# Optimization experiments

Hardware: AMD Instinct MI355X
Metric: run time of the kernel (lower is better)

## Reference

```python
"""One inference step of a 2-layer hybrid recurrent decoder trunk, run for a prompt group and a sample group that share the same weights.

Layer 0 (even): one combined input projection feeds two parallel head groups, a gated DeltaNet (8 heads, dk=dv=128) and an RG-LRU (width 1024, 8 diagonal blocks). Each group has its own width-4 causal depthwise conv. Their outputs are concatenated and sent through one output projection.
Layer 1 (odd): a chunkwise-parallel mLSTM (8 heads, dk=128, dv=256) with exponential input gate, sigmoid forget gate and running-max stabiliser.
Every layer: x <- LN(alpha*x + mixer(x)); x <- LN(alpha*x + sqReLU-MLP(x)); x <- x + sigmoid(x Wg) * (p[layer] Wp).

Inputs
  x_prompt (BATCH, SEQ, D), x_sample (DEC_BATCH, DEC_SEQ, D)
  p_prompt (DEPTH, BATCH, SEQ, 256), p_sample (DEPTH, DEC_BATCH, DEC_SEQ, 256)
  state_conv    (N_EVEN, DEC_BATCH, 3, 4096)      last 3 pre-conv rows [q|k|v|lru_x]
  state_delta   (N_EVEN, DEC_BATCH, 8, 128, 128)  gated-delta matrix state S (dk x dv)
  state_lru     (N_EVEN, DEC_BATCH, 1024)         RG-LRU hidden state
  state_mlstm_c (N_ODD, DEC_BATCH, 8, 256, 128)   stabilised mLSTM matrix memory C~ (dv x dk)
  state_mlstm_n (N_ODD, DEC_BATCH, 8, 128)        stabilised normaliser n~
  state_mlstm_m (N_ODD, DEC_BATCH, 8)             running-max stabiliser m
  followed by the weights.

Output tuple
  (y_prompt (BATCH,SEQ,D), y_sample (DEC_BATCH,DEC_SEQ,D),
   conv_p, delta_p, lru_p, mlstm_c_p, mlstm_n_p, mlstm_m_p   [leading dims N_*, BATCH],
   conv_s, delta_s, lru_s, mlstm_c_s, mlstm_n_s, mlstm_m_s   [leading dims N_*, DEC_BATCH])
  Each element has the layout of the matching state_* input.
"""
import math
import jax, jax.numpy as jnp
from jax import lax

D_MODEL = 2048
BATCH = 4
SEQ = 2048
DEPTH = 2
DEC_BATCH = 128
DEC_SEQ = 4

N_EVEN = (DEPTH + 1) // 2
N_ODD = DEPTH // 2
PLE_DIM = 256
D_FF = 4 * D_MODEL
CONV_W = 4
CHUNK = 64
LN_EPS = 1e-5
RMS_EPS = 1e-6
DN_ALPHA = (2 * DEPTH) ** 0.25
DN_BETA = (8 * DEPTH) ** -0.25

A_HEADS = D_MODEL // 256
A_DK = 128
A_DV = 128
A_QK = A_HEADS * A_DK
A_V = A_HEADS * A_DV
LRU_W = D_MODEL // 2
B_BLOCKS = 8
B_BW = LRU_W // B_BLOCKS
LRU_C = 8.0
CONV_CH = 2 * A_QK + A_V + LRU_W
PROJ_E = CONV_CH + A_V + LRU_W + 2 * A_HEADS
MIX_E = A_V + LRU_W
C_HEADS = D_MODEL // 256
C_DK = 128
C_DV = 256
C_QK = C_HEADS * C_DK
C_V = C_HEADS * C_DV
PROJ_O = 2 * C_QK + 2 * C_V + 2 * C_HEADS


F32 = jnp.float32


def layer_norm(x, g, b):
    xf = x.astype(F32)
    mu = jnp.mean(xf, -1, keepdims=True)
    var = jnp.mean(jnp.square(xf - mu), -1, keepdims=True)
    return ((xf - mu) * lax.rsqrt(var + LN_EPS) * g.astype(F32) + b.astype(F32)).astype(x.dtype)


def rms_norm(x, w):
    xf = x.astype(F32)
    return xf * lax.rsqrt(jnp.mean(xf * xf, -1, keepdims=True) + RMS_EPS) * w.astype(F32)


def l2_normalize(x):
    xf = x.astype(F32)
    return xf * lax.rsqrt(jnp.sum(xf * xf, -1, keepdims=True) + 1e-6)


def causal_conv(u, buf, w, b):
    T = u.shape[1]
    full = jnp.concatenate([buf.astype(u.dtype), u], axis=1)
    out = sum(full[:, j:j + T] * w[j] for j in range(CONV_W)) + b
    return out, full[:, T:]


def to_chunks(x, L):
    B, T, H = x.shape[:3]
    x = x.reshape((B, T // L, L, H) + x.shape[3:])
    return jnp.moveaxis(x, (1, 3), (0, 2))


def from_chunks(x):
    x = jnp.moveaxis(x, (0, 2), (1, 3))
    B, NC, L, H = x.shape[:4]
    return x.reshape((B, NC * L, H) + x.shape[4:])


def gated_delta_rule(q, k, v, g, beta, s0, L):
    """S_t = exp(g_t) S_{t-1} (I - beta_t k_t k_t^T) + beta_t k_t v_t^T ; o_t = S_t^T q_t.
    Computed exactly per token in chunks of L (WY form). q,k (B,T,H,DK); v (B,T,H,DV); g,beta (B,T,H); s0 (B,H,DK,DV)."""
    qc, kc, vc = (to_chunks(t.astype(F32), L) for t in (q, k, v))
    gc = jnp.cumsum(to_chunks(g.astype(F32), L), axis=-1)
    bc = to_chunks(beta.astype(F32), L)
    idx = jnp.arange(L)
    tril = idx[:, None] >= idx[None, :]
    decay = jnp.exp(jnp.where(tril, gc[..., :, None] - gc[..., None, :], -jnp.inf))
    kb = kc * bc[..., None]
    m_strict = jnp.where(idx[:, None] > idx[None, :],
                         jnp.einsum('nbhid,nbhjd->nbhij', kb, kc) * decay, 0.0)
    eye = jnp.eye(L, dtype=F32)
    t_inv = lax.linalg.triangular_solve(eye + m_strict, jnp.broadcast_to(eye, m_strict.shape),
                                        left_side=True, lower=True)
    u = jnp.einsum('nbhij,nbhjd->nbhid', t_inv, vc * bc[..., None])
    w = jnp.einsum('nbhij,nbhjd->nbhid', t_inv, kb * jnp.exp(gc)[..., None])
    qk = jnp.einsum('nbhid,nbhjd->nbhij', qc, kc) * decay

    def step(s, xs):
        q_i, k_i, u_i, w_i, qk_i, g_i = xs
        v_new = u_i - jnp.einsum('bhik,bhkv->bhiv', w_i, s)
        o = (jnp.einsum('bhik,bhkv->bhiv', q_i * jnp.exp(g_i)[..., None], s)
             + jnp.einsum('bhij,bhjv->bhiv', qk_i, v_new))
        g_last = g_i[..., -1:]
        s = (s * jnp.exp(g_last)[..., None]
             + jnp.einsum('bhik,bhiv->bhkv', k_i * jnp.exp(g_last - g_i)[..., None], v_new))
        return s, o

    s_fin, o = lax.scan(step, s0.astype(F32), (qc, kc, u, w, qk, gc))
    return from_chunks(o), s_fin


def rg_lru(x, r_pre, i_pre, lam, h0):
    """h_t = a_t h_{t-1} + sqrt(1-a_t^2) (i_t x_t), a_t = sigmoid(lam)^(c r_t). x (B,T,W), h0 (B,W)."""
    log_a = -LRU_C * jax.nn.sigmoid(r_pre.astype(F32)) * jax.nn.softplus(-lam.astype(F32))
    a = jnp.exp(log_a)
    bx = jnp.sqrt(-jnp.expm1(2.0 * log_a)) * jax.nn.sigmoid(i_pre.astype(F32)) * x.astype(F32)
    bx = bx.at[:, 0].add(a[:, 0] * h0.astype(F32))

    def combine(left, right):
        a1, b1 = left
        a2, b2 = right
        return a1 * a2, a2 * b1 + b2

    _, h = lax.associative_scan(combine, (a, bx), axis=1)
    return h, h[:, -1]


def mlstm_chunked(q, k, v, ig, fg, c0, n0, m0, L):
    """C_t = f_t C_{t-1} + i_t v_t k_t^T, n_t = f_t n_{t-1} + i_t k_t, h~_t = C_t q_t / max(|n_t.q_t|, 1),
    f = sigmoid(fg), i = exp(ig). State is stored stabilised: C = C~ exp(m), n = n~ exp(m).
    q,k (B,T,H,DK) (k pre-scaled); v (B,T,H,DV); ig,fg (B,T,H); c0 (B,H,DV,DK); n0 (B,H,DK); m0 (B,H)."""
    qc, kc, vc = (to_chunks(t.astype(F32), L) for t in (q, k, v))
    igc = to_chunks(ig.astype(F32), L)
    bcum = jnp.cumsum(jax.nn.log_sigmoid(to_chunks(fg.astype(F32), L)), axis=-1)
    idx = jnp.arange(L)
    tril = idx[:, None] >= idx[None, :]
    d_intra = jnp.where(tril, bcum[..., :, None] - bcum[..., None, :] + igc[..., None, :], -jnp.inf)
    g_end = bcum[..., -1:] - bcum + igc
    qk = jnp.einsum('nbhtk,nbhsk->nbhts', qc, kc)

    def step(carry, xs):
        c, n, m = carry
        q_i, k_i, v_i, b_i, d_i, ge_i, qk_i = xs
        inter = b_i + m[..., None]
        m_t = jnp.maximum(inter, jnp.max(d_i, -1))
        e = jnp.exp(inter - m_t)
        s = qk_i * jnp.exp(d_i - m_t[..., None])
        num = (e[..., None] * jnp.einsum('bhtk,bhvk->bhtv', q_i, c)
               + jnp.einsum('bhts,bhsv->bhtv', s, v_i))
        den = e * jnp.einsum('bhtk,bhk->bht', q_i, n) + jnp.sum(s, -1)
        h = num / jnp.maximum(jnp.abs(den), jnp.exp(-m_t))[..., None]
        b_last = b_i[..., -1]
        m_new = jnp.maximum(b_last + m, jnp.max(ge_i, -1))
        sc = jnp.exp(b_last + m - m_new)
        w_s = jnp.exp(ge_i - m_new[..., None])
        c = sc[..., None, None] * c + jnp.einsum('bhs,bhsv,bhsk->bhvk', w_s, v_i, k_i)
        n = sc[..., None] * n + jnp.einsum('bhs,bhsk->bhk', w_s, k_i)
        return (c, n, m_new), h

    (c, n, m), h = lax.scan(step, (c0.astype(F32), n0.astype(F32), m0.astype(F32)),
                            (qc, kc, vc, bcum, d_intra, g_end, qk))
    return from_chunks(h), c, n, m


def delta_lru_mixer(x, conv_buf, s_delta, h_lru, w_in, w_conv, b_conv, a_log, dt_bias, norm_w,
                    w_r, b_r, w_i, b_i, lam, w_out, L):
    B, T, _ = x.shape
    proj = x @ w_in
    s1 = CONV_CH
    s2 = s1 + A_V
    s3 = s2 + LRU_W
    s4 = s3 + A_HEADS
    conv_in, z, gate, a_pre, b_pre = jnp.split(proj, [s1, s2, s3, s4], axis=-1)
    conv_out, conv_new = causal_conv(conv_in, conv_buf, w_conv, b_conv)
    q, k, v, xr = jnp.split(conv_out, [A_QK, 2 * A_QK, 2 * A_QK + A_V], axis=-1)
    q = l2_normalize(jax.nn.silu(q).reshape(B, T, A_HEADS, A_DK)) * (A_DK ** -0.5)
    k = l2_normalize(jax.nn.silu(k).reshape(B, T, A_HEADS, A_DK))
    v = jax.nn.silu(v).reshape(B, T, A_HEADS, A_DV)
    g = -jnp.exp(a_log.astype(F32)) * jax.nn.softplus(a_pre.astype(F32) + dt_bias.astype(F32))
    beta = jax.nn.sigmoid(b_pre.astype(F32))
    o, s_new = gated_delta_rule(q, k, v, g, beta, s_delta, L)
    y_a = (rms_norm(o, norm_w) * jax.nn.silu(z.reshape(B, T, A_HEADS, A_DV).astype(F32))).reshape(B, T, A_V)
    xb = xr.reshape(B, T, B_BLOCKS, B_BW)
    r_pre = jnp.einsum('btnc,ncd->btnd', xb, w_r).reshape(B, T, LRU_W) + b_r
    i_pre = jnp.einsum('btnc,ncd->btnd', xb, w_i).reshape(B, T, LRU_W) + b_i
    h, h_last = rg_lru(xr, r_pre, i_pre, lam, h_lru)
    y_b = h * jax.nn.gelu(gate.astype(F32))
    y = jnp.concatenate([y_a, y_b], axis=-1).astype(x.dtype) @ w_out
    return y, conv_new, s_new, h_last


def mlstm_mixer(x, c0, n0, m0, w_in, b_ig, b_fg, norm_w, w_out, L):
    B, T, _ = x.shape
    proj = x @ w_in
    cuts = [C_QK, 2 * C_QK, 2 * C_QK + C_V, 2 * C_QK + 2 * C_V, 2 * C_QK + 2 * C_V + C_HEADS]
    q, k, v, o_pre, ig, fg = jnp.split(proj, cuts, axis=-1)
    q = q.reshape(B, T, C_HEADS, C_DK)
    k = k.reshape(B, T, C_HEADS, C_DK) * (C_DK ** -0.5)
    v = v.reshape(B, T, C_HEADS, C_DV)
    ig = ig.astype(F32) + b_ig.astype(F32)
    fg = fg.astype(F32) + b_fg.astype(F32)
    h, c, n, m = mlstm_chunked(q, k, v, ig, fg, c0, n0, m0, L)
    y = rms_norm(h, norm_w.reshape(C_HEADS, C_DV)) * jax.nn.sigmoid(o_pre.reshape(B, T, C_HEADS, C_DV).astype(F32))
    y = y.reshape(B, T, C_V).astype(x.dtype) @ w_out
    return y, c, n, m


def run_trunk(x, p, conv, delta, lru, mc, mn, mm, W):
    T = x.shape[1]
    L = math.gcd(T, CHUNK)
    conv_o, delta_o, lru_o, mc_o, mn_o, mm_o = [], [], [], [], [], []
    for layer in range(DEPTH):
        j = layer // 2
        if layer % 2 == 0:
            mix, cb, sd, hl = delta_lru_mixer(
                x, conv[j], delta[j], lru[j], W['w_in_e'][j], W['w_conv_e'][j], W['b_conv_e'][j],
                W['a_log_e'][j], W['dt_bias_e'][j], W['delta_norm_e'][j], W['lru_wr_e'][j],
                W['lru_br_e'][j], W['lru_wi_e'][j], W['lru_bi_e'][j], W['lru_lambda_e'][j],
                W['w_out_e'][j], L)
            conv_o.append(cb)
            delta_o.append(sd)
            lru_o.append(hl)
        else:
            mix, c, n, m = mlstm_mixer(
                x, mc[j], mn[j], mm[j], W['w_in_o'][j], W['b_ig_o'][j], W['b_fg_o'][j],
                W['mlstm_norm_o'][j], W['w_out_o'][j], L)
            mc_o.append(c)
            mn_o.append(n)
            mm_o.append(m)
        h = layer_norm(DN_ALPHA * x + mix.astype(x.dtype), W['ln1_g'][layer], W['ln1_b'][layer])
        ff = jnp.square(jax.nn.relu(h @ W['w_up'][layer])) @ W['w_down'][layer]
        h = layer_norm(DN_ALPHA * h + ff, W['ln2_g'][layer], W['ln2_b'][layer])
        gate = jax.nn.sigmoid((h @ W['w_ple_gate'][layer]).astype(F32))
        x = (h.astype(F32) + gate * (p[layer] @ W['w_ple'][layer]).astype(F32)).astype(x.dtype)
    return (x, jnp.stack(conv_o), jnp.stack(delta_o), jnp.stack(lru_o),
            jnp.stack(mc_o), jnp.stack(mn_o), jnp.stack(mm_o))


def setup_inputs(seed: int = 0) -> dict:
    key = jax.random.key(seed)
    ks = iter(jax.random.split(key, 48))

    def nrm(shape, scale):
        return jax.random.normal(next(ks), shape, F32) * scale

    def unif(shape, lo, hi):
        return jax.random.uniform(next(ks), shape, F32, lo, hi)

    d = {}
    d['x_prompt'] = nrm((BATCH, SEQ, D_MODEL), 1.0)
    d['x_sample'] = nrm((DEC_BATCH, DEC_SEQ, D_MODEL), 1.0)
    d['p_prompt'] = nrm((DEPTH, BATCH, SEQ, PLE_DIM), 1.0)
    d['p_sample'] = nrm((DEPTH, DEC_BATCH, DEC_SEQ, PLE_DIM), 1.0)
    d['state_conv'] = nrm((N_EVEN, DEC_BATCH, CONV_W - 1, CONV_CH), 1.0)
    d['state_delta'] = nrm((N_EVEN, DEC_BATCH, A_HEADS, A_DK, A_DV), 0.3)
    d['state_lru'] = nrm((N_EVEN, DEC_BATCH, LRU_W), 0.5)
    d['state_mlstm_c'] = nrm((N_ODD, DEC_BATCH, C_HEADS, C_DV, C_DK), 0.3)
    d['state_mlstm_n'] = nrm((N_ODD, DEC_BATCH, C_HEADS, C_DK), 0.3)
    d['state_mlstm_m'] = unif((N_ODD, DEC_BATCH, C_HEADS), 0.0, 2.0)
    d['w_in_e'] = nrm((N_EVEN, D_MODEL, PROJ_E), D_MODEL ** -0.5)
    d['w_conv_e'] = nrm((N_EVEN, CONV_W, CONV_CH), CONV_W ** -0.5)
    d['b_conv_e'] = nrm((N_EVEN, CONV_CH), 0.01)
    d['a_log_e'] = jnp.log(unif((N_EVEN, A_HEADS), 1.0, 16.0))
    dt = jnp.exp(unif((N_EVEN, A_HEADS), math.log(1e-3), math.log(1e-1)))
    d['dt_bias_e'] = dt + jnp.log(-jnp.expm1(-dt))
    d['delta_norm_e'] = 1.0 + nrm((N_EVEN, A_DV), 0.02)
    d['lru_wr_e'] = nrm((N_EVEN, B_BLOCKS, B_BW, B_BW), B_BW ** -0.5)
    d['lru_br_e'] = nrm((N_EVEN, LRU_W), 0.01)
    d['lru_wi_e'] = nrm((N_EVEN, B_BLOCKS, B_BW, B_BW), B_BW ** -0.5)
    d['lru_bi_e'] = nrm((N_EVEN, LRU_W), 0.01)
    u = unif((N_EVEN, LRU_W), 0.9, 0.999) ** (1.0 / LRU_C)
    d['lru_lambda_e'] = jnp.log(u) - jnp.log1p(-u)
    d['w_out_e'] = nrm((N_EVEN, MIX_E, D_MODEL), MIX_E ** -0.5 * DN_BETA)
    d['w_in_o'] = nrm((N_ODD, D_MODEL, PROJ_O), D_MODEL ** -0.5)
    d['b_ig_o'] = nrm((N_ODD, C_HEADS), 0.1)
    d['b_fg_o'] = jnp.linspace(3.0, 6.0, C_HEADS, dtype=F32)[None, :] + nrm((N_ODD, C_HEADS), 0.1)
    d['mlstm_norm_o'] = 1.0 + nrm((N_ODD, C_V), 0.02)
    d['w_out_o'] = nrm((N_ODD, C_V, D_MODEL), C_V ** -0.5 * DN_BETA)
    d['ln1_g'] = 1.0 + nrm((DEPTH, D_MODEL), 0.02)
    d['ln1_b'] = nrm((DEPTH, D_MODEL), 0.02)
    d['ln2_g'] = 1.0 + nrm((DEPTH, D_MODEL), 0.02)
    d['ln2_b'] = nrm((DEPTH, D_MODEL), 0.02)
    d['w_up'] = nrm((DEPTH, D_MODEL, D_FF), D_MODEL ** -0.5)
    d['w_down'] = nrm((DEPTH, D_FF, D_MODEL), D_FF ** -0.5 * DN_BETA)
    d['w_ple'] = nrm((DEPTH, PLE_DIM, D_MODEL), PLE_DIM ** -0.5 * 0.5)
    d['w_ple_gate'] = nrm((DEPTH, D_MODEL, D_MODEL), D_MODEL ** -0.5)
    return d


def reference(x_prompt, x_sample, p_prompt, p_sample, state_conv, state_delta, state_lru,
              state_mlstm_c, state_mlstm_n, state_mlstm_m, w_in_e, w_conv_e, b_conv_e, a_log_e,
              dt_bias_e, delta_norm_e, lru_wr_e, lru_br_e, lru_wi_e, lru_bi_e, lru_lambda_e, w_out_e,
              w_in_o, b_ig_o, b_fg_o, mlstm_norm_o, w_out_o, ln1_g, ln1_b, ln2_g, ln2_b, w_up, w_down,
              w_ple, w_ple_gate):
    W = dict(w_in_e=w_in_e, w_conv_e=w_conv_e, b_conv_e=b_conv_e, a_log_e=a_log_e,
             dt_bias_e=dt_bias_e, delta_norm_e=delta_norm_e, lru_wr_e=lru_wr_e, lru_br_e=lru_br_e,
             lru_wi_e=lru_wi_e, lru_bi_e=lru_bi_e, lru_lambda_e=lru_lambda_e, w_out_e=w_out_e,
             w_in_o=w_in_o, b_ig_o=b_ig_o, b_fg_o=b_fg_o, mlstm_norm_o=mlstm_norm_o, w_out_o=w_out_o,
             ln1_g=ln1_g, ln1_b=ln1_b, ln2_g=ln2_g, ln2_b=ln2_b, w_up=w_up, w_down=w_down,
             w_ple=w_ple, w_ple_gate=w_ple_gate)
    bp = x_prompt.shape[0]
    z_conv = jnp.zeros((N_EVEN, bp, CONV_W - 1, CONV_CH), x_prompt.dtype)
    z_delta = jnp.zeros((N_EVEN, bp, A_HEADS, A_DK, A_DV), F32)
    z_lru = jnp.zeros((N_EVEN, bp, LRU_W), F32)
    z_c = jnp.zeros((N_ODD, bp, C_HEADS, C_DV, C_DK), F32)
    z_n = jnp.zeros((N_ODD, bp, C_HEADS, C_DK), F32)
    z_m = jnp.zeros((N_ODD, bp, C_HEADS), F32)
    y_prompt, conv_p, delta_p, lru_p, mc_p, mn_p, mm_p = run_trunk(
        x_prompt, p_prompt, z_conv, z_delta, z_lru, z_c, z_n, z_m, W)
    y_sample, conv_s, delta_s, lru_s, mc_s, mn_s, mm_s = run_trunk(
        x_sample, p_sample, state_conv, state_delta, state_lru,
        state_mlstm_c, state_mlstm_n, state_mlstm_m, W)
    return (y_prompt, y_sample, conv_p, delta_p, lru_p, mc_p, mn_p, mm_p,
            conv_s, delta_s, lru_s, mc_s, mn_s, mm_s)
```

## Files before the change

### kernel.hip

```cpp
#include <hip/hip_runtime.h>
#include <hip/hip_cooperative_groups.h>
#include <cstdio>
#include <cstdint>
namespace cg = cooperative_groups;

#ifndef PROBE_MASK
#define PROBE_MASK 0
#endif
#define PROBE_P (-1)
#define PROBE_SUB 0
#ifndef MK_N_LAUNCHES
#define MK_N_LAUNCHES 1
#endif

namespace pg8 {
#define PG8_LAS __attribute__((address_space(3)))
typedef unsigned short bf16_t;
typedef short bf16x8 __attribute__((ext_vector_type(8)));
typedef float f32x4 __attribute__((ext_vector_type(4)));
typedef unsigned u32x4 __attribute__((ext_vector_type(4)));
constexpr int BM = 256, BK = 64, HALF = 128, HTB = HALF * BK * 2, STAGE_BYTES = 8 * HTB, NXCD = 8, WGM = 8;

__host__ __device__ __forceinline__ int lds_byte(int r, int c) { const int st = (r >> 4) * 2 + (c >> 5), rr = r & 15, cc = c & 31, ob = rr * 64 + cc * 2; return st * 1024 + (ob ^ (((ob >> 9) & 1) << 5)); }
__host__ __device__ __forceinline__ void stage_rc(int b, int& R, int& C) { const int st = b / 1024, sb = b % 1024, swz = sb ^ (((sb >> 9) & 1) << 5); R = (st >> 1) * 16 + swz / 64; C = (st & 1) * 32 + (swz % 64) / 2; }
__host__ __device__ __forceinline__ int perm32(int rho) { const int n = rho >> 4, i = rho & 15; return 8 * (i >> 2) + 4 * n + (i & 3); }

struct Unit { int pm, pn, kt0, nkt, dst; };
struct Gemm { const bf16_t* A; const bf16_t* Bt; int M, N, K; };

struct StaticOrder {
    int nM, nN, nwg, G, c, T;
    __host__ __device__ void init(int M, int N, int K, int G_, int c_) { nM = M / BM; nN = N / BM; nwg = nM * nN; G = G_; c = c_; T = K / BK; }
    __host__ __device__ bool next(int i, Unit& u) const {
        const long L = (long)i * G + c; if (L >= nwg) return false;
        int wgid = (int)L; { const int q = nwg / NXCD, r = nwg % NXCD, xcd = wgid % NXCD, off = wgid / NXCD; wgid = (xcd < r ? xcd * (q + 1) : r * (q + 1) + (xcd - r) * q) + off; }
        const int nig = WGM * nN, gid = wgid / nig, fm = gid * WGM, gsz = (nM - fm) < WGM ? (nM - fm) : WGM;
        u.pm = fm + ((wgid % nig) % gsz); u.pn = (wgid % nig) / gsz; u.kt0 = 0; u.nkt = T; u.dst = 0; return true;
    }
    __device__ __forceinline__ void a_ready(const Unit&) const {}
    __device__ __forceinline__ void done(const Unit&) const {}
};
struct StreamK {
    int nN, T, P, ntot, c;
    __host__ __device__ void init(int M, int N, int K, int G, int c_) { nN = N / BM; T = K / BK; ntot = (M / BM) * nN * T; P = (((ntot + G - 1) / G) + 1) & ~1; c = c_; }
    __host__ __device__ bool next(int i, Unit& u) const {
        int s = c * P; const int e = (s + P < ntot) ? s + P : ntot;
        for (int k = 0; ; ++k) { if (s >= e) return false; const int tile = s / T, kt0 = s - tile * T; const int n = (T - kt0 < e - s) ? T - kt0 : e - s;
            if (k == i) { u.pm = tile / nN; u.pn = tile - u.pm * nN; u.kt0 = kt0; u.nkt = n; u.dst = kt0 ? 1 : 0; return true; }
            s += n; }
    }
    __device__ __forceinline__ void a_ready(const Unit&) const {}
    __device__ __forceinline__ void done(const Unit&) const {}
};
struct MainSplit {
    int T, c;
    __host__ __device__ void init(int K, int c_) { T = K / BK; c = c_; }
    __host__ __device__ bool next(int i, Unit& u) const {
        if (i == 0) { u.pm = c >> 3; u.pn = c & 7; u.kt0 = 0; u.nkt = T; u.dst = 0; return true; }
        if (i == 1) { const int lt = c >> 4, j = c & 15; u.pm = 32 + (lt >> 3); u.pn = lt & 7; u.nkt = T >> 4; u.kt0 = j * u.nkt; u.dst = 1 + j; return true; }
        return false;
    }
    __device__ __forceinline__ void a_ready(const Unit&) const {}
    __device__ __forceinline__ void done(const Unit&) const {}
};
__host__ __device__ __forceinline__ bool split_tile(int tile, int T, int P) { return (tile * T) / P != ((tile + 1) * T - 1) / P; }

__device__ __forceinline__ unsigned cvt_pk_bf16(float lo, float hi) { unsigned r; asm volatile("v_cvt_pk_bf16_f32 %0, %1, %2" : "=v"(r) : "v"(lo), "v"(hi)); return r; }

__device__ __forceinline__ float pg_bflo(unsigned w) { return __builtin_bit_cast(float, w << 16); }
__device__ __forceinline__ float pg_bfhi(unsigned w) { return __builtin_bit_cast(float, w & 0xffff0000u); }
__device__ __forceinline__ void store_chunk(const f32x4 (&acc)[2][2][4][2], const Unit& u, float* C1, int ldc, int wr, int wc, int fr, int fq) {
    const int row0 = u.pm * BM + wr * 64 + fr, col0 = u.pn * BM + wc * 32 + 8 * fq; float* Cb = C1 + ((long)(u.dst - 1) * 512 - 8192) * (long)ldc;
#pragma unroll
    for (int ai = 0; ai < 2; ++ai)
#pragma unroll
        for (int m = 0; m < 4; ++m) { float* rowp = Cb + (size_t)(row0 + ai * HALF + m * 16) * ldc + col0;
#pragma unroll
            for (int bj = 0; bj < 2; ++bj) { *(f32x4*)(rowp + bj * HALF) = acc[ai][bj][m][0]; *(f32x4*)(rowp + bj * HALF + 4) = acc[ai][bj][m][1]; } }
}
struct EpiLnStat {
    static constexpr bool PERM = true, AFTER_DRAIN = false;
    bf16_t* VB; float* ST; const bf16_t* resid; float* C1; int ldc; int mrows; float alpha;
    __device__ __forceinline__ void operator()(const f32x4 (&acc)[2][2][4][2], const Unit& u, int wr, int wc, int fr, int fq) const {
        if (u.dst) { store_chunk(acc, u, C1, ldc, wr, wc, fr, fq); return; }
        const int row0 = u.pm * BM + wr * 64 + fr, col0 = u.pn * BM + wc * 32 + 8 * fq;
        u32x4 rq[2];
#pragma unroll
        for (int bj = 0; bj < 2; ++bj) rq[bj] = *(const u32x4*)(resid + (size_t)(row0) * ldc + col0 + bj * HALF);
#pragma unroll
        for (int idx = 0; idx < 8; ++idx) { const int ai = idx >> 2, m = idx & 3; const int row = row0 + ai * HALF + m * 16; float s = 0.f, ss = 0.f;
                u32x4 rc[2] = {rq[0], rq[1]};
                if (idx + 1 < 8) { const int nrow = row0 + ((idx + 1) >> 2) * HALF + ((idx + 1) & 3) * 16;
#pragma unroll
                    for (int bj = 0; bj < 2; ++bj) rq[bj] = *(const u32x4*)(resid + (size_t)nrow * ldc + col0 + bj * HALF); }
#pragma unroll
                for (int bj = 0; bj < 2; ++bj) { const size_t off = (size_t)row * ldc + col0 + bj * HALF; const u32x4 r = rc[bj];
                    f32x4 v0 = acc[ai][bj][m][0], v1 = acc[ai][bj][m][1];
                    v0[0] += alpha * pg_bflo(r.x); v0[1] += alpha * pg_bfhi(r.x); v0[2] += alpha * pg_bflo(r.y); v0[3] += alpha * pg_bfhi(r.y);
                    v1[0] += alpha * pg_bflo(r.z); v1[1] += alpha * pg_bfhi(r.z); v1[2] += alpha * pg_bflo(r.w); v1[3] += alpha * pg_bfhi(r.w);
                    s += ((v0[0] + v0[1]) + (v0[2] + v0[3])) + ((v1[0] + v1[1]) + (v1[2] + v1[3]));
                    ss += ((v0[0] * v0[0] + v0[1] * v0[1]) + (v0[2] * v0[2] + v0[3] * v0[3])) + ((v1[0] * v1[0] + v1[1] * v1[1]) + (v1[2] * v1[2] + v1[3] * v1[3]));
                    u32x4 w; w.x = cvt_pk_bf16(v0[0], v0[1]); w.y = cvt_pk_bf16(v0[2], v0[3]); w.z = cvt_pk_bf16(v1[0], v1[1]); w.w = cvt_pk_bf16(v1[2], v1[3]);
                    *(u32x4*)(VB + off) = w; }
                s += __shfl_xor(s, 16); s += __shfl_xor(s, 32); ss += __shfl_xor(ss, 16); ss += __shfl_xor(ss, 32);
                if (fq == 0) { float* sp = ST + (((size_t)u.pn * mrows + row) * 4 + wc) * 2; sp[0] = s; sp[1] = ss; } }
    }
};
struct EpiCombine {
    static constexpr bool PERM = true, AFTER_DRAIN = false;
    const bf16_t* h2; const bf16_t* pw; bf16_t* xb; float* outf; float* C1; int ldc;
    __device__ __forceinline__ void operator()(const f32x4 (&acc)[2][2][4][2], const Unit& u, int wr, int wc, int fr, int fq) const {
        if (u.dst) { store_chunk(acc, u, C1, ldc, wr, wc, fr, fq); return; }
        const int row0 = u.pm * BM + wr * 64 + fr, col0 = u.pn * BM + wc * 32 + 8 * fq;
        u32x4 hq[2], pq[2];
#pragma unroll
        for (int bj = 0; bj < 2; ++bj) { const size_t o0 = (size_t)row0 * ldc + col0 + bj * HALF; hq[bj] = *(const u32x4*)(h2 + o0); pq[bj] = *(const u32x4*)(pw + o0); }
#pragma unroll
        for (int idx = 0; idx < 8; ++idx) { const int ai = idx >> 2, m = idx & 3; const int row = row0 + ai * HALF + m * 16;
                u32x4 hc[2] = {hq[0], hq[1]}, pc[2] = {pq[0], pq[1]};
                if (idx + 1 < 8) { const int nrow = row0 + ((idx + 1) >> 2) * HALF + ((idx + 1) & 3) * 16;
#pragma unroll
                    for (int bj = 0; bj < 2; ++bj) { const size_t on = (size_t)nrow * ldc + col0 + bj * HALF; hq[bj] = *(const u32x4*)(h2 + on); pq[bj] = *(const u32x4*)(pw + on); } }
#pragma unroll
                for (int bj = 0; bj < 2; ++bj) { const size_t off = (size_t)row * ldc + col0 + bj * HALF; const u32x4 hh = hc[bj], pp = pc[bj];
                    const f32x4 a0 = acc[ai][bj][m][0], a1 = acc[ai][bj][m][1]; f32x4 o0, o1;
                    o0[0] = pg_bflo(hh.x) + pg_bflo(pp.x) / (1.f + __expf(-a0[0])); o0[1] = pg_bfhi(hh.x) + pg_bfhi(pp.x) / (1.f + __expf(-a0[1]));
                    o0[2] = pg_bflo(hh.y) + pg_bflo(pp.y) / (1.f + __expf(-a0[2])); o0[3] = pg_bfhi(hh.y) + pg_bfhi(pp.y) / (1.f + __expf(-a0[3]));
                    o1[0] = pg_bflo(hh.z) + pg_bflo(pp.z) / (1.f + __expf(-a1[0])); o1[1] = pg_bfhi(hh.z) + pg_bfhi(pp.z) / (1.f + __expf(-a1[1]));
                    o1[2] = pg_bflo(hh.w) + pg_bflo(pp.w) / (1.f + __expf(-a1[2])); o1[3] = pg_bfhi(hh.w) + pg_bfhi(pp.w) / (1.f + __expf(-a1[3]));
                    u32x4 w; w.x = cvt_pk_bf16(o0[0], o0[1]); w.y = cvt_pk_bf16(o0[2], o0[3]); w.z = cvt_pk_bf16(o1[0], o1[1]); w.w = cvt_pk_bf16(o1[2], o1[3]);
                    *(u32x4*)(xb + off) = w;
                    if (outf) { *(f32x4*)(outf + off) = o0; *(f32x4*)(outf + off + 4) = o1; } } }
    }
};
template <int ACT> struct EpiBf16 {
    static constexpr bool PERM = true, AFTER_DRAIN = false;
    bf16_t* O; int ldc; float* gates; int gate_pn;
    __device__ __forceinline__ void operator()(const f32x4 (&acc)[2][2][4][2], const Unit& u, int wr, int wc, int fr, int fq) const {
        const int row0 = u.pm * BM + wr * 64 + fr; const int col0 = u.pn * BM + wc * 32 + 8 * fq;
        const bool gt = (gates != nullptr) && (u.pn == gate_pn) && (wc == 0) && (fq < 2);
#pragma unroll
        for (int ai = 0; ai < 2; ++ai)
#pragma unroll
            for (int m = 0; m < 4; ++m) { const int row = row0 + ai * HALF + m * 16; bf16_t* rowp = O + (size_t)row * ldc + col0;
#pragma unroll
                for (int bj = 0; bj < 2; ++bj) { f32x4 v0 = acc[ai][bj][m][0], v1 = acc[ai][bj][m][1];
                    if (ACT == 1) {
#pragma unroll
                        for (int j = 0; j < 4; ++j) { const float a = fmaxf(v0[j], 0.f), b = fmaxf(v1[j], 0.f); v0[j] = a * a; v1[j] = b * b; } }
                    u32x4 w; w.x = cvt_pk_bf16(v0[0], v0[1]); w.y = cvt_pk_bf16(v0[2], v0[3]); w.z = cvt_pk_bf16(v1[0], v1[1]); w.w = cvt_pk_bf16(v1[2], v1[3]);
                    *(u32x4*)(rowp + bj * HALF) = w; }
                if (gt) { float* gp = gates + (size_t)row * 16 + 8 * fq; *(f32x4*)gp = acc[ai][0][m][0]; *(f32x4*)(gp + 4) = acc[ai][0][m][1]; } }
    }
};

template <class Epi, class Sched, bool ALIGN_EPI = false, bool SP2 = false>
__device__ __forceinline__ void gemm_phase(PG8_LAS unsigned char* lds, const Gemm g, const Sched& S, const Epi& E, const int tid) {
    const int wid = __builtin_amdgcn_readfirstlane(tid >> 6), lane = tid & 63, wr = wid >> 2, wc = wid & 3, fr = lane & 15, fq = lane >> 4;
    const int K = g.K;
    unsigned voffA[2], voffB[2];
#pragma unroll
    for (int i = 0; i < 2; ++i) { int R, C; stage_rc(tid * 16 + i * 8192, R, C); const int Rb = Epi::PERM ? ((R & ~31) + perm32(R & 31)) : R;
        voffA[i] = (unsigned)(R * K + C) * 2u; voffB[i] = (unsigned)(Rb * K + C) * 2u; }
    const size_t kstep = (size_t)(BK * 2);
    const size_t hstep = (size_t)HALF * K * 2;
    const size_t tstep = 2 * hstep;
    const unsigned ldsw = (unsigned)wid * 1024u;
    const int aoff = lds_byte(wr * 64 + fr, fq * 8), boff = lds_byte(wc * 32 + fr, fq * 8);
#define PG8_SA(b, h) (((b) * 2 + (h)) * HTB)
#define PG8_SB(b, h) ((4 + (b) * 2 + (h)) * HTB)
#define PG8_STAGE(bufoff, gbase, voff) do { _Pragma("unroll") for (int _i = 0; _i < 2; ++_i) \
        __builtin_amdgcn_global_load_lds((const unsigned*)((const char*)(gbase) + (voff)[_i]), (PG8_LAS unsigned*)(lds + (bufoff) + ldsw + _i * 8192), 16, 0, 0); } while (0)
#define PG8_LDA(dst, b, h) do { _Pragma("unroll") for (int m = 0; m < 4; ++m) _Pragma("unroll") for (int k = 0; k < 2; ++k) dst[m][k] = *(const PG8_LAS bf16x8*)(lds + PG8_SA(b, h) + aoff + m * 2048 + k * 1024); } while (0)
#define PG8_LDB(dst, b, h) do { _Pragma("unroll") for (int n = 0; n < 2; ++n) _Pragma("unroll") for (int k = 0; k < 2; ++k) dst[n][k] = *(const PG8_LAS bf16x8*)(lds + PG8_SB(b, h) + boff + n * 2048 + k * 1024); } while (0)
#define PG8_MMA(ai, bj, At, Bt) do { __builtin_amdgcn_s_setprio(1); _Pragma("unroll") for (int m = 0; m < 4; ++m) _Pragma("unroll") for (int n = 0; n < 2; ++n) _Pragma("unroll") for (int k = 0; k < 2; ++k) \
        acc[ai][bj][m][n] = __builtin_amdgcn_mfma_f32_16x16x32_bf16(Bt[n][k], At[m][k], acc[ai][bj][m][n], 0, 0, 0); __builtin_amdgcn_s_setprio(0); } while (0)
#define PG8_WAIT_V(n) asm volatile("s_waitcnt vmcnt(" #n ")" ::: "memory")
#define PG8_WAIT_L(n) asm volatile("s_waitcnt lgkmcnt(" #n ")" ::: "memory")
#define PG8_BAR __builtin_amdgcn_s_barrier()
#define PG8_SCHED __builtin_amdgcn_sched_barrier(0)
    Unit cur, nxt; int ui = 0;
    if (!S.next(0, cur)) return;
    f32x4 acc[2][2][4][2];
#pragma unroll
    for (int a = 0; a < 2; ++a)
#pragma unroll
        for (int b = 0; b < 2; ++b)
#pragma unroll
            for (int m = 0; m < 4; ++m)
#pragma unroll
                for (int n = 0; n < 2; ++n) acc[a][b][m][n] = (f32x4){0.f, 0.f, 0.f, 0.f};
    bf16x8 At[4][2], B0[2][2], B1[2][2];
    const char* cA = (const char*)g.A + (size_t)cur.pm * tstep + (size_t)cur.kt0 * kstep; const char* cB = (const char*)g.Bt + (size_t)cur.pn * tstep + (size_t)cur.kt0 * kstep;
    S.a_ready(cur);
    if constexpr (SP2) {
        PG8_STAGE(PG8_SB(0, 0), cB, voffB); PG8_STAGE(PG8_SB(0, 1), cB + hstep, voffB); PG8_STAGE(PG8_SA(0, 0), cA, voffA); PG8_STAGE(PG8_SA(0, 1), cA + hstep, voffA);
        if (wr == 1) PG8_BAR;
        PG8_WAIT_V(2); PG8_BAR;
        PG8_STAGE(PG8_SB(1, 0), cB + kstep, voffB); PG8_STAGE(PG8_SA(1, 0), cA + kstep, voffA); PG8_STAGE(PG8_SB(1, 1), cB + hstep + kstep, voffB);
        PG8_WAIT_V(6); PG8_BAR;
    } else {
        PG8_STAGE(PG8_SB(0, 0), cB, voffB); PG8_STAGE(PG8_SA(0, 0), cA, voffA); PG8_STAGE(PG8_SB(0, 1), cB + hstep, voffB); PG8_STAGE(PG8_SA(0, 1), cA + hstep, voffA);
        if (wr == 1) PG8_BAR;
        PG8_WAIT_V(4); PG8_BAR;
        PG8_STAGE(PG8_SB(1, 0), cB + kstep, voffB); PG8_STAGE(PG8_SA(1, 0), cA + kstep, voffA); PG8_STAGE(PG8_SB(1, 1), cB + hstep + kstep, voffB);
        PG8_WAIT_V(6); PG8_BAR;
    }
    for (;;) {
        const bool has_next = S.next(ui + 1, nxt);
        const char* nA = has_next ? (const char*)g.A + (size_t)nxt.pm * tstep + (size_t)nxt.kt0 * kstep : cA; const char* nB = has_next ? (const char*)g.Bt + (size_t)nxt.pn * tstep + (size_t)nxt.kt0 * kstep : cB;
        const int nt = cur.nkt;
        for (int t = 0; t < nt; t += 2) {
            const bool last = (t == nt - 2);
            const char* a1 = cA + (size_t)(t + 1) * kstep;
            const char* a2 = last ? nA : cA + (size_t)(t + 2) * kstep; const char* b2 = last ? nB : cB + (size_t)(t + 2) * kstep;
            const char* a3 = a2 + kstep; const char* b3 = b2 + kstep;
            if (last && has_next) S.a_ready(nxt);
            if constexpr (SP2) {
            PG8_LDB(B0, 0, 0); PG8_LDB(B1, 0, 1); PG8_SCHED; PG8_LDA(At, 0, 0); PG8_STAGE(PG8_SA(1, 1), a1 + hstep, voffA);
            PG8_WAIT_V(8); PG8_WAIT_L(0); PG8_BAR; PG8_MMA(0, 0, At, B0); PG8_MMA(0, 1, At, B1); PG8_BAR; PG8_SCHED;
            PG8_LDA(At, 0, 1); PG8_STAGE(PG8_SB(0, 0), b2, voffB); PG8_STAGE(PG8_SB(0, 1), b2 + hstep, voffB); PG8_STAGE(PG8_SA(0, 0), a2, voffA);
            PG8_WAIT_V(8); PG8_WAIT_L(0); PG8_BAR; PG8_MMA(1, 0, At, B0); PG8_MMA(1, 1, At, B1); PG8_BAR; PG8_SCHED;
            PG8_LDB(B0, 1, 0); PG8_LDB(B1, 1, 1); PG8_SCHED; PG8_LDA(At, 1, 0); PG8_STAGE(PG8_SA(0, 1), a2 + hstep, voffA);
            PG8_WAIT_V(8); PG8_WAIT_L(0); PG8_BAR; PG8_MMA(0, 0, At, B0); PG8_MMA(0, 1, At, B1); PG8_BAR; PG8_SCHED;
            PG8_LDA(At, 1, 1); PG8_STAGE(PG8_SB(1, 0), b3, voffB); PG8_STAGE(PG8_SB(1, 1), b3 + hstep, voffB); PG8_STAGE(PG8_SA(1, 0), a3, voffA);
            PG8_WAIT_V(8); PG8_WAIT_L(0); PG8_BAR; PG8_MMA(1, 0, At, B0); PG8_MMA(1, 1, At, B1); PG8_BAR; PG8_SCHED;
            } else {
            PG8_LDB(B0, 0, 0); PG8_SCHED; PG8_LDA(At, 0, 0); PG8_STAGE(PG8_SA(1, 1), a1 + hstep, voffA);
            PG8_WAIT_L(8); PG8_BAR; PG8_WAIT_L(0); PG8_MMA(0, 0, At, B0); PG8_BAR; PG8_SCHED;
            PG8_LDB(B1, 0, 1); PG8_STAGE(PG8_SB(0, 0), b2, voffB);
            PG8_BAR; PG8_WAIT_L(0); PG8_MMA(0, 1, At, B1); PG8_BAR;
            PG8_LDA(At, 0, 1); PG8_STAGE(PG8_SA(0, 0), a2, voffA);
            PG8_BAR; PG8_WAIT_L(0); PG8_MMA(1, 0, At, B0); PG8_BAR; PG8_SCHED;
            PG8_STAGE(PG8_SB(0, 1), b2 + hstep, voffB);
            PG8_WAIT_V(6); PG8_BAR; PG8_MMA(1, 1, At, B1); PG8_BAR;
            PG8_LDB(B0, 1, 0); PG8_SCHED; PG8_LDA(At, 1, 0); PG8_STAGE(PG8_SA(0, 1), a2 + hstep, voffA);
            PG8_WAIT_L(8); PG8_BAR; PG8_WAIT_L(0); PG8_MMA(0, 0, At, B0); PG8_BAR; PG8_SCHED;
            PG8_LDB(B1, 1, 1); PG8_STAGE(PG8_SB(1, 0), b3, voffB);
            PG8_BAR; PG8_WAIT_L(0); PG8_MMA(0, 1, At, B1); PG8_BAR;
            PG8_LDA(At, 1, 1); PG8_STAGE(PG8_SA(1, 0), a3, voffA);
            PG8_BAR; PG8_WAIT_L(0); PG8_MMA(1, 0, At, B0); PG8_BAR; PG8_SCHED;
            PG8_STAGE(PG8_SB(1, 1), b3 + hstep, voffB);
            PG8_WAIT_V(6); PG8_BAR; PG8_MMA(1, 1, At, B1); PG8_BAR;
            }
        }
        if constexpr (ALIGN_EPI) { if (wr == 0) PG8_BAR; }
        E(acc, cur, wr, wc, fr, fq); S.done(cur);
        if (!has_next) break;
#pragma unroll
        for (int a = 0; a < 2; ++a)
#pragma unroll
            for (int b = 0; b < 2; ++b)
#pragma unroll
                for (int m = 0; m < 4; ++m)
#pragma unroll
                    for (int n = 0; n < 2; ++n) acc[a][b][m][n] = (f32x4){0.f, 0.f, 0.f, 0.f};
        cur = nxt; cA = nA; cB = nB; ++ui;
        if constexpr (ALIGN_EPI) { if (wr == 1) PG8_BAR; }
    }
    PG8_WAIT_V(0);
    if constexpr (!ALIGN_EPI) { if (wr == 0) PG8_BAR; }
    PG8_BAR;
#undef PG8_SA
#undef PG8_SB
#undef PG8_STAGE
#undef PG8_LDA
#undef PG8_LDB
#undef PG8_MMA
#undef PG8_WAIT_V
#undef PG8_WAIT_L
#undef PG8_BAR
#undef PG8_SCHED
}
}

constexpr int NWAVES = 8, NTHR = 512;
constexpr int D = 2048, FF = 8192, PLE = 256;
constexpr int TP = 2048, BP = 4, TS = 4, BS = 128;
constexpr int MP = BP * TP, MS = BS * TS, M = MP + MS;
constexpr int NPROJ = 6160, NPROJ_PAD = 6400;
constexpr int NH = 8;
constexpr float LN_EPS = 1e-5f, RMS_EPS = 1e-6f;
constexpr float DN_ALPHA = 1.41421356237f;

constexpr size_t MiB = 1u << 20;
constexpr size_t WS_CTL = 0;
constexpr size_t WS_WINE = 1 * MiB;
constexpr size_t WS_WOUTE = WS_WINE + 25 * MiB;
constexpr size_t WS_WINO = WS_WOUTE + 8 * MiB;
constexpr size_t WS_WOUTO = WS_WINO + 25 * MiB;
constexpr size_t WS_WUP = WS_WOUTO + 8 * MiB;
constexpr size_t WS_WDOWN = WS_WUP + 64 * MiB;
constexpr size_t WS_WPLE = WS_WDOWN + 64 * MiB;
constexpr size_t WS_WGATE = WS_WPLE + 2 * MiB;
constexpr size_t WS_XB = WS_WGATE + 16 * MiB;
constexpr size_t WS_MIX = WS_XB + 34 * MiB;
constexpr size_t WS_H = WS_MIX + 34 * MiB;
constexpr size_t WS_H2 = WS_H + 34 * MiB;
constexpr size_t WS_PW = WS_H2 + 34 * MiB;
constexpr size_t WS_PB = WS_PW + 34 * MiB;
constexpr size_t WS_GATES = WS_PB + 9 * MiB;
constexpr size_t WS_PROJ = WS_GATES + 1 * MiB;
constexpr size_t WS_PART0 = WS_PROJ + 136 * MiB;
constexpr size_t WS_PART1 = WS_PART0 + 68 * MiB;
constexpr size_t WS_LRUW = WS_PART1 + 68 * MiB;
constexpr size_t WS_END = WS_LRUW + 1 * MiB;
constexpr size_t WS_DG = WS_PART0;
constexpr size_t WS_DB = WS_PART0 + 32 * MiB;
constexpr size_t WS_DS = WS_PART0 + 64 * MiB;
constexpr size_t WS_DQ = WS_PART0 + 96 * MiB;
constexpr size_t WS_DO = WS_PART0 + 112 * MiB;
constexpr size_t WS_DD = WS_PART0 + 128 * MiB;
constexpr size_t WS_DF = WS_PART0 + 129 * MiB;
constexpr size_t WS_MC = WS_PART0;
constexpr size_t WS_MN = WS_PART0 + 64 * MiB;
constexpr size_t WS_MM = WS_PART0 + 65 * MiB;
constexpr size_t WS_LRU_HL = WS_H;
constexpr size_t WS_LRU_P = WS_H + 16 * MiB;
constexpr size_t WS_LRU_END = WS_H + 32 * MiB;

constexpr size_t O_Y = 0;
constexpr size_t O_CONVP = (size_t)M * D;
constexpr size_t O_DELTAP = O_CONVP + (size_t)BP * 3 * 4096;
constexpr size_t O_LRUP = O_DELTAP + (size_t)BP * 8 * 128 * 128;
constexpr size_t O_MCP = O_LRUP + (size_t)BP * 1024;
constexpr size_t O_MNP = O_MCP + (size_t)BP * 8 * 256 * 128;
constexpr size_t O_MMP = O_MNP + (size_t)BP * 8 * 128;
constexpr size_t O_CONVS = O_MMP + (size_t)BP * 8;
constexpr size_t O_DELTAS = O_CONVS + (size_t)BS * 3 * 4096;
constexpr size_t O_LRUS = O_DELTAS + (size_t)BS * 8 * 128 * 128;
constexpr size_t O_MCS = O_LRUS + (size_t)BS * 1024;
constexpr size_t O_MNS = O_MCS + (size_t)BS * 8 * 256 * 128;
constexpr size_t O_MMS = O_MNS + (size_t)BS * 8 * 128;
constexpr size_t O_END = O_MMS + (size_t)BS * 8;

constexpr int LDS_BYTES = 147456;
constexpr int LDS_CTL_OFF = 131072;

#define LAS __attribute__((address_space(3)))
typedef unsigned short bf16;
typedef unsigned v4u __attribute__((ext_vector_type(4)));
typedef unsigned v2u __attribute__((ext_vector_type(2)));
typedef float f32x4 __attribute__((ext_vector_type(4)));
#define LDS_WAIT() asm volatile("s_waitcnt lgkmcnt(0)" ::: "memory")
__device__ __forceinline__ unsigned f2bf(float f) { unsigned u = __builtin_bit_cast(unsigned, f); return (u + 0x7fffu + ((u >> 16) & 1u)) >> 16; }
__device__ __forceinline__ unsigned pk2(float lo, float hi) { return f2bf(lo) | (f2bf(hi) << 16); }
__device__ __forceinline__ float bf2f(unsigned short b) { return __builtin_bit_cast(float, ((unsigned)b) << 16); }
__device__ __forceinline__ float bflo(unsigned w) { return __builtin_bit_cast(float, w << 16); }
__device__ __forceinline__ float bfhi(unsigned w) { return __builtin_bit_cast(float, w & 0xffff0000u); }
__device__ __forceinline__ float fexp(float x) { return __builtin_amdgcn_exp2f(x * 1.4426950408889634f); }
__device__ __forceinline__ float sigm(float x) { return __builtin_amdgcn_rcpf(1.f + fexp(-x)); }
__device__ __forceinline__ float siluf(float x) { return x * sigm(x); }
__device__ __forceinline__ float softplusf(float x) { return fmaxf(x, 0.f) + log1pf(expf(-fabsf(x))); }
__device__ __forceinline__ float logsigf(float x) { return -softplusf(-x); }
__device__ __forceinline__ float neg_expm1(float y) {
    const float ser = -y * (1.f + y * (0.5f + y * (0.16666667f + y * (0.041666668f + y * (0.008333334f + y * 0.0013888889f)))));
    return (y > -0.25f) ? ser : 1.f - fexp(y);
}
__device__ __forceinline__ float gelu_tanh(float x) { const float u = 0.7978845608028654f * (x + 0.044715f * x * x * x); return x * sigm(2.f * u); }
__device__ __forceinline__ float wave_sum(float v) {
#pragma unroll
    for (int o = 1; o < 64; o <<= 1) v += __shfl_xor(v, o);
    return v;
}

#define XB_TMO      128
#define XB_XCNT(j)  (256  + 64 * (j))
#define XB_XSUB(j)  (1280 + 64 * (j))
#define XB_XGEN(j)  (2304 + 64 * (j))
#define XB_TOP      3328
#define XB_TOPGEN   3392
#define XCD_BAR_WORDS 3456
#define XB_SPIN_CAP (1u << 22)
__device__ __forceinline__ unsigned xb_ld(unsigned* p)              { return __hip_atomic_load(p, __ATOMIC_RELAXED, __HIP_MEMORY_SCOPE_AGENT); }
__device__ __forceinline__ unsigned xb_add(unsigned* p, unsigned v) { return __hip_atomic_fetch_add(p, v, __ATOMIC_RELAXED, __HIP_MEMORY_SCOPE_AGENT); }
__device__ __forceinline__ unsigned xb_xcc_id() { return (unsigned)__builtin_amdgcn_s_getreg((3 << 11) | 20) & 0xFu; }
#define XB_SPIN(cond, bar) do { unsigned _sp = 0; while (cond) { __builtin_amdgcn_s_sleep(1); \
    if ((++_sp & 255u) == 0u) { if (xb_ld(&(bar)[XB_TMO])) break; if (_sp > XB_SPIN_CAP) { atomicAdd(&(bar)[XB_TMO], 1u); break; } } } } while (0)
struct XcdBarrier { unsigned* bar; unsigned x; volatile LAS unsigned* st; };
__device__ __forceinline__ XcdBarrier xcd_barrier_post(unsigned* bar, volatile LAS unsigned* st) {
    XcdBarrier b; b.bar = bar; b.x = xb_xcc_id(); b.st = st;
    if (threadIdx.x == 0) (void)xb_add(&bar[XB_XCNT(b.x)], 1u);
    return b;
}
__device__ __forceinline__ void xcd_barrier_complete(unsigned* bar, unsigned x, unsigned& nloc, unsigned& nx) {
    const unsigned G = gridDim.x * gridDim.y * gridDim.z;
    unsigned sum, cnt, mine, sp = 0u;
    for (;;) {
        sum = 0u; cnt = 0u; mine = 0u;
#pragma unroll
        for (unsigned j = 0; j < 16; ++j) { const unsigned c = xb_ld(&bar[XB_XCNT(j)]); sum += c; cnt += (c > 0u) ? 1u : 0u; mine = (j == x) ? c : mine; }
        if (sum == G) break;
        __builtin_amdgcn_s_sleep(1);
        if ((++sp & 255u) == 0u) { if (xb_ld(&bar[XB_TMO])) break; if (sp > XB_SPIN_CAP) { atomicAdd(&bar[XB_TMO], 1u); break; } }
    }
    nloc = mine > 0u ? mine : 1u; nx = cnt > 0u ? cnt : 1u;
}
__device__ __forceinline__ void xcd_barrier(const XcdBarrier& b) {
    asm volatile("s_waitcnt vmcnt(0)" ::: "memory");
    __syncthreads();
    if (threadIdx.x == 0) {
        unsigned* bar = b.bar;
        __builtin_amdgcn_s_waitcnt(0);
        unsigned nloc = b.st[0], nx = b.st[1];
        if (nloc == 0u) { xcd_barrier_complete(bar, b.x, nloc, nx); b.st[0] = nloc; b.st[1] = nx; }
        const unsigned old = xb_add(&bar[XB_XSUB(b.x)], 1u);
        const unsigned gen = old / nloc;
        if (old + 1u == (gen + 1u) * nloc) {
            __builtin_amdgcn_fence(__ATOMIC_RELEASE, "agent");
            asm volatile("s_waitcnt vmcnt(0)" ::: "memory");
            const unsigned og = xb_add(&bar[XB_TOP], 1u);
            const unsigned tg = og / nx;
            if (og + 1u == (tg + 1u) * nx) xb_add(&bar[XB_TOPGEN], 1u);
            else XB_SPIN(xb_ld(&bar[XB_TOPGEN]) == tg, bar);
            __builtin_amdgcn_fence(__ATOMIC_ACQUIRE, "agent");
            xb_add(&bar[XB_XGEN(b.x)], 1u);
            asm volatile("s_waitcnt vmcnt(0)" ::: "memory");
        } else {
            XB_SPIN(xb_ld(&bar[XB_XGEN(b.x)]) == gen, bar);
            __builtin_amdgcn_fence(__ATOMIC_ACQUIRE, "agent");
            asm volatile("s_waitcnt vmcnt(0)" ::: "memory");
        }
    }
    __syncthreads();
}

struct Args { const float* in[35]; float* out; unsigned char* ws; int ph_lo, ph_hi; };
typedef const __attribute__((address_space(4))) Args* ArgsP;
enum { I_XP = 0, I_XS, I_PP, I_PS, I_SCONV, I_SDELTA, I_SLRU, I_SMC, I_SMN, I_SMM, I_WINE, I_WCONV, I_BCONV, I_ALOG, I_DTB, I_DNORM, I_LWR, I_LBR, I_LWI, I_LBI, I_LLAM, I_WOUTE,
       I_WINO, I_BIG, I_BFG, I_MNORM, I_WOUTO, I_LN1G, I_LN1B, I_LN2G, I_LN2B, I_WUP, I_WDOWN, I_WPLE, I_WGATE };

struct TDesc { const float* W; bf16* WT; int K, N, Npad, item; };
__device__ __forceinline__ void t_load(const TDesc& d, int lane, f32x4 (&v)[8]) {
    const int nblk = d.Npad / 32, kb = d.item / nblk, nb = d.item % nblk, k0 = 64 * kb, n0 = 32 * nb;
    const int r = lane >> 3, c4 = lane & 7; const bool ok = (n0 + 4 * c4) < d.N;
#pragma unroll
    for (int i = 0; i < 8; ++i) v[i] = ok ? __builtin_nontemporal_load((const f32x4*)(d.W + (size_t)(k0 + 8 * i + r) * d.N + n0 + 4 * c4)) : (f32x4){0.f, 0.f, 0.f, 0.f};
}
__device__ __forceinline__ void t_finish(const TDesc& d, LAS float* scr, int lane, const f32x4 (&v)[8]) {
    const int nblk = d.Npad / 32, kb = d.item / nblk, nb = d.item % nblk, k0 = 64 * kb, n0 = 32 * nb;
    const int r = lane >> 3, c4 = lane & 7;
#pragma unroll
    for (int i = 0; i < 8; ++i) { LAS float* q = scr + (8 * i + r) * 33 + 4 * c4; q[0] = v[i].x; q[1] = v[i].y; q[2] = v[i].z; q[3] = v[i].w; }
    LDS_WAIT(); asm volatile("" ::: "memory");
    const int c = lane & 7;
#pragma unroll
    for (int j = 0; j < 4; ++j) { const int n = (lane >> 3) + 8 * j; const LAS float* s = scr + (8 * c) * 33 + n;
        v4u o; o.x = pk2(s[0 * 33], s[1 * 33]); o.y = pk2(s[2 * 33], s[3 * 33]); o.z = pk2(s[4 * 33], s[5 * 33]); o.w = pk2(s[6 * 33], s[7 * 33]);
        *(v4u*)(d.WT + (size_t)(n0 + n) * d.K + k0 + 8 * c) = o; }
    LDS_WAIT(); asm volatile("" ::: "memory");
}
__device__ __forceinline__ void p0_transpose_item(const float* W, int K, int N, int Npad, bf16* WT, LAS float* scr, int item, int lane) {
    const TDesc d{W, WT, K, N, Npad, item}; f32x4 v[8]; t_load(d, lane, v); t_finish(d, scr, lane, v);
}
template <int N> __device__ __forceinline__ void row_to_bf16(const float* src, bf16* dst, int lane) {
    f32x4 v[N / 256];
#pragma unroll
    for (int j = 0; j < N / 256; ++j) v[j] = __builtin_nontemporal_load((const f32x4*)(src + j * 256 + lane * 4));
#pragma unroll
    for (int j = 0; j < N / 256; ++j) { v2u o; o.x = pk2(v[j].x, v[j].y); o.y = pk2(v[j].z, v[j].w); *(v2u*)(dst + j * 256 + lane * 4) = o; }
}
namespace cv { constexpr int I_IN = (D / 64) * (NPROJ_PAD / 32), I_SQ = (D / 64) * (D / 32), I_UP = (D / 64) * (FF / 32), I_DN = (FF / 64) * (D / 32), I_PL = (PLE / 64) * (D / 32);
               constexpr int N_FIRST = I_IN + I_PL + 128, N_REST = I_IN + 2 * I_SQ + 2 * I_UP + 2 * I_DN + I_PL + 2 * I_SQ;
               constexpr int R_IN0 = 6200;
               constexpr int R_G1 = I_SQ + I_UP + I_SQ + I_IN + I_SQ + I_PL + I_SQ;
               constexpr int R_IN1 = R_G1 + I_UP;
               constexpr int R_SCAN = R_IN1 - 6200;
               constexpr int R_UP0 = R_IN1 + I_DN;
               static_assert(R_UP0 + I_DN == N_REST && R_SCAN > R_G1 && R_SCAN > R_IN0, "conversion ranges"); }
__device__ __forceinline__ void convert_first_item(ArgsP a, LAS float* scr, int r, int lane) {
    unsigned char* ws = a->ws;
    if (r < cv::I_IN) { p0_transpose_item(a->in[I_WINE], D, NPROJ, NPROJ_PAD, (bf16*)(ws + WS_WINE), scr, r, lane); return; } r -= cv::I_IN;
    if (r < cv::I_PL) { p0_transpose_item(a->in[I_WPLE], PLE, D, D, (bf16*)(ws + WS_WPLE), scr, r, lane); return; } r -= cv::I_PL;
    { const int mat = r / 64, blk = (r / 8) & 7; p0_transpose_item(a->in[mat == 0 ? I_LWR : I_LWI] + (size_t)blk * 16384, 128, 128, 128, (bf16*)(ws + WS_LRUW) + (size_t)(mat * 8 + blk) * 16384, scr, r % 8, lane); }
}
__device__ __forceinline__ TDesc decode_rest(ArgsP a, int r) {
    using namespace cv; unsigned char* ws = a->ws;
    if (r < I_SQ) return TDesc{a->in[I_WOUTE], (bf16*)(ws + WS_WOUTE), D, D, D, r}; r -= I_SQ;
    if (r < I_UP) return TDesc{a->in[I_WUP], (bf16*)(ws + WS_WUP), D, FF, FF, r}; r -= I_UP;
    if (r < I_SQ) return TDesc{a->in[I_WGATE], (bf16*)(ws + WS_WGATE), D, D, D, r}; r -= I_SQ;
    if (r < I_IN) return TDesc{a->in[I_WINO], (bf16*)(ws + WS_WINO), D, NPROJ, NPROJ_PAD, r}; r -= I_IN;
    if (r < I_SQ) return TDesc{a->in[I_WOUTO], (bf16*)(ws + WS_WOUTO), D, D, D, r}; r -= I_SQ;
    if (r < I_PL) return TDesc{a->in[I_WPLE] + (size_t)PLE * D, (bf16*)(ws + WS_WPLE) + (size_t)PLE * D, PLE, D, D, r}; r -= I_PL;
    if (r < I_SQ) return TDesc{a->in[I_WGATE] + (size_t)D * D, (bf16*)(ws + WS_WGATE) + (size_t)D * D, D, D, D, r}; r -= I_SQ;
    if (r < I_UP) return TDesc{a->in[I_WUP] + (size_t)D * FF, (bf16*)(ws + WS_WUP) + (size_t)D * FF, D, FF, FF, r}; r -= I_UP;
    if (r < I_DN) return TDesc{a->in[I_WDOWN], (bf16*)(ws + WS_WDOWN), FF, D, D, r}; r -= I_DN;
    return TDesc{a->in[I_WDOWN] + (size_t)D * FF, (bf16*)(ws + WS_WDOWN) + (size_t)D * FF, FF, D, D, r};
}
__device__ __forceinline__ void convert_range(ArgsP a, LAS float* scr, int first, int last, int widx, int nw, int lane) {
    int it = first + widx;
    TDesc dA, dB; f32x4 vA[8], vB[8];
    if (it < last) { dA = decode_rest(a, it); t_load(dA, lane, vA);
#pragma unroll 1
        for (;;) {
            const int itB = it + nw; const bool hasB = itB < last;
            if (hasB) { dB = decode_rest(a, itB); t_load(dB, lane, vB); }
            t_finish(dA, scr, lane, vA);
            if (!hasB) break;
            it = itB + nw; const bool hasA = it < last;
            if (hasA) { dA = decode_rest(a, it); t_load(dA, lane, vA); }
            t_finish(dB, scr, lane, vB);
            if (!hasA) break;
        } }
}
__device__ __forceinline__ void phase_convert(ArgsP a, LAS unsigned char* lds, int gw, int NGW, int wave, int lane) {
    unsigned char* ws = a->ws;
    LAS float* scr = (LAS float*)(lds + wave * 16384);
    for (int it = gw; it < cv::N_FIRST; it += NGW) convert_first_item(a, scr, it, lane);
    bf16* xb = (bf16*)(ws + WS_XB);
    for (int m = gw; m < M; m += NGW) {
        const float* src = m < MP ? a->in[I_XP] + (size_t)m * D : a->in[I_XS] + (size_t)(m - MP) * D;
        row_to_bf16<D>(src, xb + (size_t)m * D, lane);
    }
    bf16* pb = (bf16*)(ws + WS_PB);
    for (int r = gw; r < 2 * M; r += NGW) {
        const int l = r / M, m = r % M;
        const float* src = m < MP ? a->in[I_PP] + ((size_t)l * MP + m) * PLE : a->in[I_PS] + ((size_t)l * MS + (m - MP)) * PLE;
        row_to_bf16<PLE>(src, pb + (size_t)r * PLE, lane);
    }
}

__device__ __forceinline__ float conv_in(const bf16* proj, int row0, int tq, int ch, const float* cstate) {
    if (tq >= 0) return bf2f(proj[(size_t)(row0 + tq) * NPROJ_PAD + ch]);
    return cstate ? cstate[(3 + tq) * 4096 + ch] : 0.f;
}
__device__ __forceinline__ float conv4(const bf16* proj, int row0, int t, int ch, const float* cstate, const float* wconv, const float* bconv) {
    float acc = bconv[ch];
#pragma unroll
    for (int j = 0; j < 4; ++j) acc += wconv[j * 4096 + ch] * conv_in(proj, row0, t - 3 + j, ch, cstate);
    return acc;
}

__device__ __forceinline__ void delta_rec_item(ArgsP a, LAS unsigned char* lds, int row0, int T, int h, const float* cstate, const float* S0, float* Sout, const int tid) {
    const int lane = tid & 63, wave = tid >> 6, c = tid & 127, r = tid >> 7;
    const bf16* proj = (const bf16*)(a->ws + WS_PROJ); const float* gates = (const float*)(a->ws + WS_GATES); bf16* mix = (bf16*)(a->ws + WS_MIX);
    const float* wconv = a->in[I_WCONV]; const float* bconv = a->in[I_BCONV];
    LAS float* act = (LAS float*)lds;
    LAS float* nrm = act + 4 * 384;
    LAS float* gb = nrm + 8;
    LAS float* red = gb + 8;
    LAS float* red2 = red + 512;
    LAS float* obuf = red2 + 512;
    float s[32];
#pragma unroll
    for (int i = 0; i < 32; ++i) s[i] = S0 ? S0[(size_t)(32 * r + i) * 128 + c] : 0.f;
    const float aexp = fexp(a->in[I_ALOG][h]), dtb = a->in[I_DTB][h];
#pragma unroll 1
    for (int t0 = 0; t0 < T; t0 += 4) {
#pragma unroll
        for (int j = 0; j < 3; ++j) { const int idx = tid + 512 * j, tok = idx / 384, chl = idx % 384, part = chl >> 7, i = chl & 127;
            const int ch = part * 1024 + h * 128 + i;
            act[tok * 384 + chl] = siluf(conv4(proj, row0, t0 + tok, ch, cstate, wconv, bconv)); }
        __syncthreads();
        { const int tok = wave >> 1, part = wave & 1; const float x0 = act[tok * 384 + part * 128 + lane], x1 = act[tok * 384 + part * 128 + 64 + lane];
          const float ss = wave_sum(x0 * x0 + x1 * x1); if (lane == 0) nrm[tok * 2 + part] = rsqrtf(ss + 1e-6f) * (part == 0 ? 0.08838834764831845f : 1.f); }
        if (tid < 4) { const int row = row0 + t0 + tid; const float g = -aexp * softplusf(gates[(size_t)row * 16 + h] + dtb); gb[tid * 2] = fexp(g); gb[tid * 2 + 1] = sigm(gates[(size_t)row * 16 + 8 + h]); }
        __syncthreads();
#pragma unroll 1
        for (int tok = 0; tok < 4; ++tok) {
            const float eg = gb[tok * 2], beta = gb[tok * 2 + 1], nq = nrm[tok * 2], nk = nrm[tok * 2 + 1];
            const LAS float* qv = act + tok * 384 + 32 * r; const LAS float* kv = qv + 128;
            float ks = 0.f;
#pragma unroll
            for (int i = 0; i < 32; ++i) ks += kv[i] * s[i];
            red[r * 128 + c] = ks * nk;
            __syncthreads();
            const float kS = red[c] + red[128 + c] + red[256 + c] + red[384 + c];
            const float vnew = beta * (act[tok * 384 + 256 + c] - eg * kS);
            float os = 0.f;
#pragma unroll
            for (int i = 0; i < 32; ++i) { s[i] = eg * s[i] + (kv[i] * nk) * vnew; os += qv[i] * s[i]; }
            red2[r * 128 + c] = os * nq;
            __syncthreads();
            if (r == 0) obuf[tok * 128 + c] = red2[c] + red2[128 + c] + red2[256 + c] + red2[384 + c];
        }
        __syncthreads();
        if (wave < 4) { const int tok = wave, row = row0 + t0 + tok; const float o0 = obuf[tok * 128 + lane], o1 = obuf[tok * 128 + 64 + lane];
            const float rstd = rsqrtf(wave_sum(o0 * o0 + o1 * o1) * (1.f / 128.f) + RMS_EPS);
            const float* nw = a->in[I_DNORM];
            const float z0 = bf2f(proj[(size_t)row * NPROJ_PAD + 4096 + h * 128 + lane]), z1 = bf2f(proj[(size_t)row * NPROJ_PAD + 4096 + h * 128 + 64 + lane]);
            mix[(size_t)row * D + h * 128 + lane] = (bf16)f2bf(o0 * rstd * nw[lane] * siluf(z0));
            mix[(size_t)row * D + h * 128 + 64 + lane] = (bf16)f2bf(o1 * rstd * nw[64 + lane] * siluf(z1)); }
        __syncthreads();
    }
#pragma unroll
    for (int i = 0; i < 32; ++i) Sout[(size_t)(32 * r + i) * 128 + c] = s[i];
}

__device__ __forceinline__ void lru_rec_item(ArgsP a, LAS unsigned char* lds, int row0, int T, int n, const float* cstate, const float* h0, float* hout, const int tid) {
    const int d = tid & 127, part = tid >> 7;
    const bf16* proj = (const bf16*)(a->ws + WS_PROJ); bf16* mix = (bf16*)(a->ws + WS_MIX);
    const float* wconv = a->in[I_WCONV]; const float* bconv = a->in[I_BCONV];
    const float* wr = a->in[I_LWR] + (size_t)n * 16384; const float* wi = a->in[I_LWI] + (size_t)n * 16384;
    LAS float* xr = (LAS float*)lds;
    LAS float* red = xr + 512;
    const int chn = n * 128 + d;
    float hst = h0 ? h0[chn] : 0.f;
    const float br = a->in[I_LBR][chn], bi = a->in[I_LBI][chn], spl = softplusf(-a->in[I_LLAM][chn]);
#pragma unroll 1
    for (int t0 = 0; t0 < T; t0 += 4) {
        { const int tok = tid >> 7; xr[tok * 128 + d] = conv4(proj, row0, t0 + tok, 3072 + chn, cstate, wconv, bconv); }
        __syncthreads();
        float ar[4] = {0.f, 0.f, 0.f, 0.f}, ai[4] = {0.f, 0.f, 0.f, 0.f};
#pragma unroll 16
        for (int cc = 0; cc < 32; ++cc) { const int c = part * 32 + cc; const float w1 = wr[c * 128 + d], w2 = wi[c * 128 + d];
#pragma unroll
        for (int tok = 0; tok < 4; ++tok) { const float x = xr[tok * 128 + c]; ar[tok] += x * w1; ai[tok] += x * w2; } }
#pragma unroll
        for (int tok = 0; tok < 4; ++tok) { red[((tok * 2 + 0) * 4 + part) * 128 + d] = ar[tok]; red[((tok * 2 + 1) * 4 + part) * 128 + d] = ai[tok]; }
        __syncthreads();
        if (part == 0) {
    #pragma unroll 1
        for (int tok = 0; tok < 4; ++tok) {
                const int row = row0 + t0 + tok;
                float rp = br, ip = bi;
#pragma unroll
                for (int p = 0; p < 4; ++p) { rp += red[((tok * 2 + 0) * 4 + p) * 128 + d]; ip += red[((tok * 2 + 1) * 4 + p) * 128 + d]; }
                const float log_a = -8.f * sigm(rp) * spl;
                const float av = fexp(log_a);
                const float bx = sqrtf(neg_expm1(2.f * log_a)) * sigm(ip) * xr[tok * 128 + d];
                hst = av * hst + bx;
                const float gate = bf2f(proj[(size_t)row * NPROJ_PAD + 5120 + chn]);
                mix[(size_t)row * D + 1024 + chn] = (bf16)f2bf(hst * gelu_tanh(gate));
            }
        }
        __syncthreads();
    }
    if (part == 0) hout[chn] = hst;
}

__device__ __forceinline__ void mlstm_rec_item(ArgsP a, LAS unsigned char* lds, int row0, int T, int h, const float* C0, const float* n0, const float* m0, float* Cout, float* nout, float* mout, const int tid) {
    const int lane = tid & 63, wave = tid >> 6, v = tid & 255, kh = tid >> 8;
    const bf16* proj = (const bf16*)(a->ws + WS_PROJ); const float* gates = (const float*)(a->ws + WS_GATES); bf16* mix = (bf16*)(a->ws + WS_MIX);
    LAS float* qs = (LAS float*)lds;
    LAS float* ks = qs + 512;
    LAS float* vs = ks + 512;
    LAS float* gs = vs + 1024;
    LAS float* red = gs + 8;
    LAS float* dred = red + 1024;
    LAS float* hbuf = dred + 4;
    float cst[64];
#pragma unroll
    for (int i = 0; i < 64; ++i) cst[i] = C0 ? C0[(size_t)v * 128 + 64 * kh + i] : 0.f;
    float nst = (tid < 128) ? (n0 ? n0[tid] : 0.f) : 0.f;
    float mst = m0 ? m0[0] : 0.f;
    const float big = a->in[I_BIG][h], bfg = a->in[I_BFG][h];
#pragma unroll 1
    for (int t0 = 0; t0 < T; t0 += 4) {
#pragma unroll
        for (int j = 0; j < 4; ++j) { const int tok = j, row = row0 + t0 + tok; const bf16* pr = proj + (size_t)row * NPROJ_PAD;
            float val;
            if (tid < 128) val = bf2f(pr[h * 128 + tid]); else if (tid < 256) val = bf2f(pr[1024 + h * 128 + (tid - 128)]) * 0.08838834764831845f; else val = bf2f(pr[2048 + h * 256 + (tid - 256)]);
            if (tid < 128) qs[tok * 128 + tid] = val; else if (tid < 256) ks[tok * 128 + tid - 128] = val; else vs[tok * 256 + tid - 256] = val; }
        if (tid < 4) { const int row = row0 + t0 + tid; gs[tid * 2] = gates[(size_t)row * 16 + h] + big; gs[tid * 2 + 1] = gates[(size_t)row * 16 + 8 + h] + bfg; }
        __syncthreads();
#pragma unroll 1
        for (int tok = 0; tok < 4; ++tok) {
            const int par = tok & 1;
            const float ig = gs[tok * 2], lf = logsigf(gs[tok * 2 + 1]);
            const float mnew = fmaxf(lf + mst, ig), fp = fexp(lf + mst - mnew), ip = fexp(ig - mnew); mst = mnew;
            const float vv = vs[tok * 256 + v] * ip;
            const LAS float* kv = ks + tok * 128 + 64 * kh; const LAS float* qv = qs + tok * 128 + 64 * kh;
            float num = 0.f;
#pragma unroll
            for (int i = 0; i < 64; ++i) { cst[i] = fp * cst[i] + vv * kv[i]; num += cst[i] * qv[i]; }
            red[(par * 2 + kh) * 256 + v] = num;
            if (tid < 128) { nst = fp * nst + ip * ks[tok * 128 + tid]; const float dp = wave_sum(nst * qs[tok * 128 + tid]); if (lane == 0) dred[par * 2 + wave] = dp; }
            __syncthreads();
            if (kh == 0) { const float nm = red[(par * 2) * 256 + v] + red[(par * 2 + 1) * 256 + v]; const float den = dred[par * 2] + dred[par * 2 + 1];
                hbuf[tok * 256 + v] = nm / fmaxf(fabsf(den), fexp(-mnew)); }
        }
        __syncthreads();
        if (wave < 4) { const int tok = wave, row = row0 + t0 + tok; float hv[4]; float ss = 0.f;
#pragma unroll
            for (int j = 0; j < 4; ++j) { hv[j] = hbuf[tok * 256 + j * 64 + lane]; ss += hv[j] * hv[j]; }
            const float rstd = rsqrtf(wave_sum(ss) * (1.f / 256.f) + RMS_EPS);
            const float* nw = a->in[I_MNORM] + h * 256;
#pragma unroll
            for (int j = 0; j < 4; ++j) { const int vi = j * 64 + lane; const float op = bf2f(proj[(size_t)row * NPROJ_PAD + 4096 + h * 256 + vi]);
                mix[(size_t)row * D + h * 256 + vi] = (bf16)f2bf(hv[j] * rstd * nw[vi] * sigm(op)); } }
        __syncthreads();
    }
#pragma unroll
    for (int i = 0; i < 64; ++i) Cout[(size_t)v * 128 + 64 * kh + i] = cst[i];
    if (tid < 128) nout[tid] = nst;
    if (tid == 0) mout[0] = mst;
}


typedef short bf16x8 __attribute__((ext_vector_type(8)));
#define MFMA32(a_, b_, c_) __builtin_amdgcn_mfma_f32_16x16x32_bf16(a_, b_, c_, 0, 0, 0)

__device__ __forceinline__ void lru_prep_item(ArgsP a, LAS unsigned char* lds, int item, const int tid) {
    const int c = item & 31, n = (item >> 5) & 7, b = item >> 8;
    const int lane = tid & 63, w = __builtin_amdgcn_readfirstlane(tid >> 6), fr = lane & 15, fq = lane >> 4;
    unsigned char* ws = a->ws;
    const bf16* proj = (const bf16*)(ws + WS_PROJ);
    LAS bf16* xa = (LAS bf16*)lds;
    LAS float* xf = (LAS float*)(lds + 17408);
    LAS float* obH = (LAS float*)(lds + 51200);
    LAS float* obP = obH + 64 * 132;
    {
        const int t = tid >> 3, sub = tid & 7, ch0 = 3072 + n * 128 + sub * 16;
        const float* wconv = a->in[I_WCONV]; const float* bconv = a->in[I_BCONV];
        float x[16];
#pragma unroll
        for (int i = 0; i < 4; ++i) { const f32x4 bb = *(const f32x4*)(bconv + ch0 + 4 * i); x[4 * i] = bb.x; x[4 * i + 1] = bb.y; x[4 * i + 2] = bb.z; x[4 * i + 3] = bb.w; }
#pragma unroll
        for (int j = 0; j < 4; ++j) { const int tt = 64 * c + t - 3 + j;
            if (tt >= 0) { const bf16* pr = proj + (size_t)(b * TP + tt) * NPROJ_PAD + ch0; const v4u u0 = *(const v4u*)pr, u1 = *(const v4u*)(pr + 8);
                const unsigned uu[8] = {u0.x, u0.y, u0.z, u0.w, u1.x, u1.y, u1.z, u1.w};
#pragma unroll
                for (int i = 0; i < 4; ++i) { const f32x4 ww = *(const f32x4*)(wconv + j * 4096 + ch0 + 4 * i);
                    x[4 * i] += ww.x * bflo(uu[2 * i]); x[4 * i + 1] += ww.y * bfhi(uu[2 * i]); x[4 * i + 2] += ww.z * bflo(uu[2 * i + 1]); x[4 * i + 3] += ww.w * bfhi(uu[2 * i + 1]); } } }
        v4u o0, o1; o0.x = pk2(x[0], x[1]); o0.y = pk2(x[2], x[3]); o0.z = pk2(x[4], x[5]); o0.w = pk2(x[6], x[7]); o1.x = pk2(x[8], x[9]); o1.y = pk2(x[10], x[11]); o1.z = pk2(x[12], x[13]); o1.w = pk2(x[14], x[15]);
        *(LAS v4u*)(xa + t * 136 + sub * 16) = o0; *(LAS v4u*)(xa + t * 136 + sub * 16 + 8) = o1;
#pragma unroll
        for (int i = 0; i < 4; ++i) *(LAS f32x4*)(xf + t * 132 + sub * 16 + 4 * i) = (f32x4){x[4 * i], x[4 * i + 1], x[4 * i + 2], x[4 * i + 3]};
    }
    __syncthreads();
    const bf16* wrT = (const bf16*)(ws + WS_LRUW) + (size_t)n * 16384; const bf16* wiT = wrT + 8 * 16384;
    bf16x8 br[4], bi[4];
#pragma unroll
    for (int ks = 0; ks < 4; ++ks) { br[ks] = *(const bf16x8*)(wrT + (16 * w + fr) * 128 + 32 * ks + 8 * fq); bi[ks] = *(const bf16x8*)(wiT + (16 * w + fr) * 128 + 32 * ks + 8 * fq); }
    f32x4 accr[4], acci[4];
#pragma unroll
    for (int tb = 0; tb < 4; ++tb) { accr[tb] = (f32x4){0.f, 0.f, 0.f, 0.f}; acci[tb] = (f32x4){0.f, 0.f, 0.f, 0.f};
#pragma unroll
        for (int ks = 0; ks < 4; ++ks) { const bf16x8 af = *(const LAS bf16x8*)(xa + (16 * tb + fr) * 136 + 32 * ks + 8 * fq); accr[tb] = MFMA32(af, br[ks], accr[tb]); acci[tb] = MFMA32(af, bi[ks], acci[tb]); } }
    const int dl = 16 * w + fr, chn = n * 128 + dl;
    const float brs = a->in[I_LBR][chn], bis = a->in[I_LBI][chn], spl = softplusf(-a->in[I_LLAM][chn]);
    float Apre = 1.f, Hpre = 0.f;
#pragma unroll
    for (int tb = 0; tb < 4; ++tb) {
        float P[4], Hh[4];
#pragma unroll
        for (int j = 0; j < 4; ++j) { const int t = 16 * tb + 4 * fq + j;
            const float log_a = -8.f * sigm(accr[tb][j] + brs) * spl; const float av = fexp(log_a);
            const float bx = sqrtf(neg_expm1(2.f * log_a)) * sigm(acci[tb][j] + bis) * xf[t * 132 + dl];
            if (j == 0) { P[0] = av; Hh[0] = bx; } else { P[j] = P[j - 1] * av; Hh[j] = av * Hh[j - 1] + bx; } }
        float Ai = P[3], Hi = Hh[3];
        { const float A2 = __shfl_up(Ai, 16), H2 = __shfl_up(Hi, 16); if (fq >= 1) { Hi = Ai * H2 + Hi; Ai = A2 * Ai; } }
        { const float A2 = __shfl_up(Ai, 32), H2 = __shfl_up(Hi, 32); if (fq >= 2) { Hi = Ai * H2 + Hi; Ai = A2 * Ai; } }
        float Aex = __shfl_up(Ai, 16), Hex = __shfl_up(Hi, 16); if (fq == 0) { Aex = 1.f; Hex = 0.f; }
        const float Atb = __shfl(Ai, 48 + fr), Htb = __shfl(Hi, 48 + fr);
        const float EA = Apre * Aex, EH = Aex * Hpre + Hex;
#pragma unroll
        for (int j = 0; j < 4; ++j) { const int t = 16 * tb + 4 * fq + j; obP[t * 132 + dl] = EA * P[j]; obH[t * 132 + dl] = P[j] * EH + Hh[j]; }
        Hpre = Atb * Hpre + Htb; Apre = Apre * Atb;
    }
    if (fq == 0) { float* e = (float*)(ws + WS_LRU_END) + (size_t)item * 256; e[dl] = Apre; e[128 + dl] = Hpre; }
    __syncthreads();
    {
        const int t = tid >> 3, sub = tid & 7;
        bf16* hl = (bf16*)(ws + WS_LRU_HL) + ((size_t)item * 64 + t) * 128 + sub * 16; bf16* pp = (bf16*)(ws + WS_LRU_P) + ((size_t)item * 64 + t) * 128 + sub * 16;
        const LAS float* sh = obH + t * 132 + sub * 16; const LAS float* sp = obP + t * 132 + sub * 16;
        v4u o0, o1;
        o0.x = pk2(sh[0], sh[1]); o0.y = pk2(sh[2], sh[3]); o0.z = pk2(sh[4], sh[5]); o0.w = pk2(sh[6], sh[7]); o1.x = pk2(sh[8], sh[9]); o1.y = pk2(sh[10], sh[11]); o1.z = pk2(sh[12], sh[13]); o1.w = pk2(sh[14], sh[15]);
        *(v4u*)hl = o0; *(v4u*)(hl + 8) = o1;
        o0.x = pk2(sp[0], sp[1]); o0.y = pk2(sp[2], sp[3]); o0.z = pk2(sp[4], sp[5]); o0.w = pk2(sp[6], sp[7]); o1.x = pk2(sp[8], sp[9]); o1.y = pk2(sp[10], sp[11]); o1.z = pk2(sp[12], sp[13]); o1.w = pk2(sp[14], sp[15]);
        *(v4u*)pp = o0; *(v4u*)(pp + 8) = o1;
    }
    __syncthreads();
}
__device__ __forceinline__ void lru_out_item(ArgsP a, LAS unsigned char* lds, int item, const int tid) {
    const int c = item & 31, n = (item >> 5) & 7, b = item >> 8;
    unsigned char* ws = a->ws;
    LAS float* carry = (LAS float*)lds;
    if (tid < 128) { float cr = 0.f; const float* e = (const float*)(ws + WS_LRU_END) + (size_t)(item - c) * 256;
        float pv[31], hv_[31];
#pragma unroll
        for (int k = 0; k < 31; ++k) { const bool on = k < c; pv[k] = on ? e[k * 256 + tid] : 1.f; hv_[k] = on ? e[k * 256 + 128 + tid] : 0.f; }
#pragma unroll
        for (int k = 0; k < 31; ++k) cr = hv_[k] + pv[k] * cr;
        carry[tid] = cr; }
    __syncthreads();
    const int t = tid >> 3, sub = tid & 7, d0 = sub * 16, row = b * TP + 64 * c + t;
    const bf16* hl = (const bf16*)(ws + WS_LRU_HL) + ((size_t)item * 64 + t) * 128 + d0; const bf16* pp = (const bf16*)(ws + WS_LRU_P) + ((size_t)item * 64 + t) * 128 + d0;
    const bf16* gp = (const bf16*)(ws + WS_PROJ) + (size_t)row * NPROJ_PAD + 5120 + n * 128 + d0;
    const v4u h0 = *(const v4u*)hl, h1 = *(const v4u*)(hl + 8), p0 = *(const v4u*)pp, p1 = *(const v4u*)(pp + 8), g0 = *(const v4u*)gp, g1 = *(const v4u*)(gp + 8);
    const unsigned hu[8] = {h0.x, h0.y, h0.z, h0.w, h1.x, h1.y, h1.z, h1.w}, pu[8] = {p0.x, p0.y, p0.z, p0.w, p1.x, p1.y, p1.z, p1.w}, gu[8] = {g0.x, g0.y, g0.z, g0.w, g1.x, g1.y, g1.z, g1.w};
    float hv[16]; unsigned ou[8];
#pragma unroll
    for (int i = 0; i < 8; ++i) { hv[2 * i] = bflo(hu[i]) + bflo(pu[i]) * carry[d0 + 2 * i]; hv[2 * i + 1] = bfhi(hu[i]) + bfhi(pu[i]) * carry[d0 + 2 * i + 1];
        ou[i] = pk2(hv[2 * i] * gelu_tanh(bflo(gu[i])), hv[2 * i + 1] * gelu_tanh(bfhi(gu[i]))); }
    bf16* mp = (bf16*)(ws + WS_MIX) + (size_t)row * D + 1024 + n * 128 + d0;
    *(v4u*)mp = (v4u){ou[0], ou[1], ou[2], ou[3]}; *(v4u*)(mp + 8) = (v4u){ou[4], ou[5], ou[6], ou[7]};
    if (c == 31 && t == 63) { float* o = a->out + O_LRUP + (size_t)b * 1024 + n * 128 + d0;
#pragma unroll
        for (int i = 0; i < 4; ++i) *(f32x4*)(o + 4 * i) = (f32x4){hv[4 * i], hv[4 * i + 1], hv[4 * i + 2], hv[4 * i + 3]}; }
    __syncthreads();
}


__device__ __forceinline__ void conv16_load(const bf16* proj, int b, int tseq, int ch0, v4u (&u)[8]) {
#pragma unroll
    for (int j = 0; j < 4; ++j) { const int tt = tseq - 3 + j;
        if (tt >= 0) { const bf16* pr = proj + (size_t)(b * TP + tt) * NPROJ_PAD + ch0; u[2 * j] = *(const v4u*)pr; u[2 * j + 1] = *(const v4u*)(pr + 8); }
        else { u[2 * j] = (v4u){0u, 0u, 0u, 0u}; u[2 * j + 1] = (v4u){0u, 0u, 0u, 0u}; } }
}
__device__ __forceinline__ void conv16_compute(const v4u (&u)[8], const float* wconv, const float* bconv, int ch0, float (&x)[16]) {
#pragma unroll
    for (int i = 0; i < 4; ++i) { const f32x4 bb = *(const f32x4*)(bconv + ch0 + 4 * i); x[4 * i] = bb.x; x[4 * i + 1] = bb.y; x[4 * i + 2] = bb.z; x[4 * i + 3] = bb.w; }
#pragma unroll
    for (int j = 0; j < 4; ++j) { const unsigned uu[8] = {u[2 * j].x, u[2 * j].y, u[2 * j].z, u[2 * j].w, u[2 * j + 1].x, u[2 * j + 1].y, u[2 * j + 1].z, u[2 * j + 1].w};
#pragma unroll
        for (int i = 0; i < 4; ++i) { const f32x4 ww = *(const f32x4*)(wconv + j * 4096 + ch0 + 4 * i);
            x[4 * i] += ww.x * bflo(uu[2 * i]); x[4 * i + 1] += ww.y * bfhi(uu[2 * i]); x[4 * i + 2] += ww.z * bflo(uu[2 * i + 1]); x[4 * i + 3] += ww.w * bfhi(uu[2 * i + 1]); } }
}
__device__ __forceinline__ void conv16_compute_lds(const v4u (&u)[8], const LAS float* cw, int c0, float (&x)[16]) {
#pragma unroll
    for (int i = 0; i < 4; ++i) { const f32x4 bb = *(const LAS f32x4*)(cw + 4 * 128 + c0 + 4 * i); x[4 * i] = bb.x; x[4 * i + 1] = bb.y; x[4 * i + 2] = bb.z; x[4 * i + 3] = bb.w; }
#pragma unroll
    for (int j = 0; j < 4; ++j) { const unsigned uu[8] = {u[2 * j].x, u[2 * j].y, u[2 * j].z, u[2 * j].w, u[2 * j + 1].x, u[2 * j + 1].y, u[2 * j + 1].z, u[2 * j + 1].w};
#pragma unroll
        for (int i = 0; i < 4; ++i) { const f32x4 ww = *(const LAS f32x4*)(cw + j * 128 + c0 + 4 * i);
            x[4 * i] += ww.x * bflo(uu[2 * i]); x[4 * i + 1] += ww.y * bfhi(uu[2 * i]); x[4 * i + 2] += ww.z * bflo(uu[2 * i + 1]); x[4 * i + 3] += ww.w * bfhi(uu[2 * i + 1]); } }
}
__device__ __forceinline__ void conv16_prompt(const bf16* proj, const float* wconv, const float* bconv, int b, int tseq, int ch0, float (&x)[16]) {
    v4u u[8]; conv16_load(proj, b, tseq, ch0, u); conv16_compute(u, wconv, bconv, ch0, x);
}
__device__ __forceinline__ void st16_bf16(LAS bf16* p, const float (&x)[16]) {
    v4u o0, o1; o0.x = pk2(x[0], x[1]); o0.y = pk2(x[2], x[3]); o0.z = pk2(x[4], x[5]); o0.w = pk2(x[6], x[7]); o1.x = pk2(x[8], x[9]); o1.y = pk2(x[10], x[11]); o1.z = pk2(x[12], x[13]); o1.w = pk2(x[14], x[15]);
    *(LAS v4u*)p = o0; *(LAS v4u*)(p + 8) = o1;
}
__device__ __forceinline__ v2u pack4(const f32x4 v) { v2u o; o.x = pk2(v.x, v.y); o.y = pk2(v.z, v.w); return o; }
__device__ __forceinline__ bf16x8 zero8() { return (bf16x8){0, 0, 0, 0, 0, 0, 0, 0}; }

__device__ __forceinline__ void delta_prep_item(ArgsP a, LAS unsigned char* lds, int item, const int tid) {
    const int c = item & 31, h = (item >> 5) & 7, b = item >> 8;
    const int lane = tid & 63, w = __builtin_amdgcn_readfirstlane(tid >> 6), fr = lane & 15, fq = lane >> 4;
    unsigned char* ws = a->ws;
    const bf16* proj = (const bf16*)(ws + WS_PROJ);
    LAS bf16* Kn = (LAS bf16*)lds;
    LAS bf16* Qn = (LAS bf16*)(lds + 17408);
    LAS bf16* KdT = (LAS bf16*)(lds + 34816);
    LAS bf16* RX = (LAS bf16*)(lds + 53248);
    LAS bf16* Mm = (LAS bf16*)(lds + 90112);
    LAS bf16* QKd = (LAS bf16*)(lds + 99328);
    LAS bf16* Td = (LAS bf16*)(lds + 108544);
    LAS bf16* RT = (LAS bf16*)(lds + 111616) + w * 768;
    LAS float* gl = (LAS float*)(lds + 123904);
    LAS float* gcs = gl + 64;
    LAS float* bet = gcs + 64;
    const int t = tid >> 3, sub = tid & 7;
    {
        if (sub == 0) { const float* gt = (const float*)(ws + WS_GATES) + (size_t)(b * TP + 64 * c + t) * 16;
            gl[t] = -fexp(a->in[I_ALOG][h]) * softplusf(gt[h] + a->in[I_DTB][h]); bet[t] = sigm(gt[8 + h]); }
        __syncthreads();
        if (w == 0) { float v = gl[lane];
#pragma unroll
            for (int o = 1; o < 64; o <<= 1) { const float u = __shfl_up(v, o); if (lane >= o) v += u; }
            gcs[lane] = v; }
        __syncthreads();
    }
    {
        const float* wconv = a->in[I_WCONV]; const float* bconv = a->in[I_BCONV];
        const float gc = gcs[t], glast = gcs[63], beta = bet[t];
        const float ec = fexp(gc), ed = fexp(glast - gc);
        float x[16], y[16];
        conv16_prompt(proj, wconv, bconv, b, 64 * c + t, 1024 + h * 128 + sub * 16, x);
        float ss = 0.f;
#pragma unroll
        for (int i = 0; i < 16; ++i) { x[i] = siluf(x[i]); ss += x[i] * x[i]; }
        ss += __shfl_xor(ss, 1); ss += __shfl_xor(ss, 2); ss += __shfl_xor(ss, 4);
        const float rk = rsqrtf(ss + 1e-6f);
#pragma unroll
        for (int i = 0; i < 16; ++i) x[i] *= rk;
        st16_bf16(Kn + t * 136 + sub * 16, x);
#pragma unroll
        for (int i = 0; i < 16; ++i) KdT[(sub * 16 + i) * 72 + t] = (bf16)f2bf(x[i] * ed);
#pragma unroll
        for (int i = 0; i < 16; ++i) y[i] = x[i] * (beta * ec);
        st16_bf16(RX + t * 264 + 128 + sub * 16, y);
        conv16_prompt(proj, wconv, bconv, b, 64 * c + t, h * 128 + sub * 16, x);
        ss = 0.f;
#pragma unroll
        for (int i = 0; i < 16; ++i) { x[i] = siluf(x[i]); ss += x[i] * x[i]; }
        ss += __shfl_xor(ss, 1); ss += __shfl_xor(ss, 2); ss += __shfl_xor(ss, 4);
        const float rq = rsqrtf(ss + 1e-6f) * 0.08838834764831845f;
#pragma unroll
        for (int i = 0; i < 16; ++i) x[i] *= rq;
        st16_bf16(Qn + t * 136 + sub * 16, x);
        conv16_prompt(proj, wconv, bconv, b, 64 * c + t, 2048 + h * 128 + sub * 16, x);
#pragma unroll
        for (int i = 0; i < 16; ++i) x[i] = siluf(x[i]) * beta;
        st16_bf16(RX + t * 264 + sub * 16, x);
    }
    __syncthreads();
    {
        const int ib = w >> 1;
#pragma unroll
        for (int jj = 0; jj < 2; ++jj) { const int jb = 2 * (w & 1) + jj;
            f32x4 ak = (f32x4){0.f, 0.f, 0.f, 0.f}, aq = (f32x4){0.f, 0.f, 0.f, 0.f};
            if (jb <= ib) {
#pragma unroll
                for (int ks = 0; ks < 4; ++ks) { const bf16x8 bfr = *(const LAS bf16x8*)(Kn + (16 * jb + fr) * 136 + 32 * ks + 8 * fq);
                    const bf16x8 afk = *(const LAS bf16x8*)(Kn + (16 * ib + fr) * 136 + 32 * ks + 8 * fq), afq = *(const LAS bf16x8*)(Qn + (16 * ib + fr) * 136 + 32 * ks + 8 * fq);
                    ak = MFMA32(afk, bfr, ak); aq = MFMA32(afq, bfr, aq); } }
            const int col = 16 * jb + fr; const float gcc = gcs[col];
#pragma unroll
            for (int j = 0; j < 4; ++j) { const int row = 16 * ib + 4 * fq + j; const float dec = (row >= col) ? fexp(gcs[row] - gcc) : 0.f;
                Mm[row * 72 + col] = (bf16)f2bf(row > col ? -bet[row] * ak[j] * dec : 0.f);
                QKd[row * 72 + col] = (bf16)f2bf(aq[j] * dec); }
        }
    }
    __syncthreads();
    if (w == 0) { const int blk = lane >> 4, col = lane & 15; float xi[16];
#pragma unroll
        for (int i = 0; i < 16; ++i) { float acc = (i == col) ? 1.f : 0.f; const LAS bf16* mr = Mm + (16 * blk + i) * 72 + 16 * blk;
#pragma unroll
            for (int j = 0; j < i; ++j) acc += bf2f(mr[j]) * xi[j];
            xi[i] = acc; }
#pragma unroll
        for (int i = 0; i < 16; ++i) Td[(blk * 16 + i) * 24 + col] = (bf16)f2bf(xi[i]); }
    f32x4 rhs[2][4];
#pragma unroll
    for (int cbl = 0; cbl < 2; ++cbl)
#pragma unroll
        for (int bb = 0; bb < 4; ++bb)
#pragma unroll
            for (int j = 0; j < 4; ++j) rhs[cbl][bb][j] = bf2f(RX[(16 * bb + 4 * fq + j) * 264 + 32 * w + 16 * cbl + fr]);
    __syncthreads();
#pragma unroll
    for (int cbl = 0; cbl < 2; ++cbl) { const int cb = 2 * w + cbl;
#pragma unroll
        for (int bb = 0; bb < 4; ++bb) {
            f32x4 acc = rhs[cbl][bb];
#pragma unroll
            for (int ks = 0; ks < 2; ++ks) { if (32 * ks < 16 * bb) { const bool ok = (32 * ks + 8 * fq) < 16 * bb;
                const bf16x8 af = ok ? *(const LAS bf16x8*)(Mm + (16 * bb + fr) * 72 + 32 * ks + 8 * fq) : zero8();
                const bf16x8 bf_ = ok ? *(const LAS bf16x8*)(RX + (16 * cb + fr) * 72 + 32 * ks + 8 * fq) : zero8();
                acc = MFMA32(af, bf_, acc); } }
            *(LAS v2u*)(RT + (16 * cbl + fr) * 24 + 4 * fq) = pack4(acc);
            asm volatile("s_waitcnt lgkmcnt(0)" ::: "memory");
            const bool ok2 = fq < 2;
            const bf16x8 af2 = ok2 ? *(const LAS bf16x8*)(Td + (bb * 16 + fr) * 24 + 8 * fq) : zero8();
            const bf16x8 bf2 = ok2 ? *(const LAS bf16x8*)(RT + (16 * cbl + fr) * 24 + 8 * fq) : zero8();
            const f32x4 xb4 = MFMA32(af2, bf2, ((f32x4){0.f, 0.f, 0.f, 0.f}));
            *(LAS v2u*)(RX + (16 * cb + fr) * 72 + 16 * bb + 4 * fq) = pack4(xb4);
            asm volatile("s_waitcnt lgkmcnt(0)" ::: "memory");
        }
    }
    __syncthreads();
    {
        v4u* gout = (v4u*)(ws + WS_DG) + ((size_t)item * 8 + w) * 4 * 64 + lane;
        bf16x8 kb[2];
#pragma unroll
        for (int kt = 0; kt < 2; ++kt) kb[kt] = *(const LAS bf16x8*)(KdT + (16 * w + fr) * 72 + 32 * kt + 8 * fq);
#pragma unroll
        for (int ks = 0; ks < 4; ++ks) { f32x4 g0 = (f32x4){0.f, 0.f, 0.f, 0.f}, g1 = (f32x4){0.f, 0.f, 0.f, 0.f};
#pragma unroll
            for (int kt = 0; kt < 2; ++kt) { const bf16x8 a0 = *(const LAS bf16x8*)(RX + (128 + 32 * ks + fr) * 72 + 32 * kt + 8 * fq), a1 = *(const LAS bf16x8*)(RX + (128 + 32 * ks + 16 + fr) * 72 + 32 * kt + 8 * fq);
                g0 = MFMA32(a0, kb[kt], g0); g1 = MFMA32(a1, kb[kt], g1); }
            const v2u p0 = pack4(-g0), p1 = pack4(-g1); gout[ks * 64] = (v4u){p0.x, p0.y, p1.x, p1.y}; }
        v2u* bout = (v2u*)(ws + WS_DB) + ((size_t)item * 64 + w) * 64 + lane;
#pragma unroll
        for (int s2 = 0; s2 < 8; ++s2) { f32x4 bc = (f32x4){0.f, 0.f, 0.f, 0.f};
#pragma unroll
            for (int kt = 0; kt < 2; ++kt) { const bf16x8 ub = *(const LAS bf16x8*)(RX + (16 * s2 + fr) * 72 + 32 * kt + 8 * fq); bc = MFMA32(kb[kt], ub, bc); }
            bout[(size_t)s2 * 8 * 64] = pack4(bc); }
    }
    {
        const int tb = w >> 1, half = w & 1; const float ect = fexp(gcs[16 * tb + fr]);
        bf16x8 qk[2];
#pragma unroll
        for (int kt = 0; kt < 2; ++kt) qk[kt] = *(const LAS bf16x8*)(QKd + (16 * tb + fr) * 72 + 32 * kt + 8 * fq);
        v4u* qout = (v4u*)(ws + WS_DQ) + ((size_t)item * 4 + tb) * 4 * 64 + lane;
#pragma unroll
        for (int kk = 0; kk < 2; ++kk) { const int ks = 2 * half + kk; v2u pk[2];
#pragma unroll
            for (int hf = 0; hf < 2; ++hf) { const int db = 2 * ks + hf; f32x4 acc = (f32x4){0.f, 0.f, 0.f, 0.f};
#pragma unroll
                for (int kt = 0; kt < 2; ++kt) { const bf16x8 wa = *(const LAS bf16x8*)(RX + (128 + 16 * db + fr) * 72 + 32 * kt + 8 * fq); acc = MFMA32(wa, qk[kt], acc); }
                const v2u qn4 = *(const LAS v2u*)(Qn + (16 * tb + fr) * 136 + 16 * db + 4 * fq);
                f32x4 qp; qp.x = bflo(qn4.x) * ect - acc.x; qp.y = bfhi(qn4.x) * ect - acc.y; qp.z = bflo(qn4.y) * ect - acc.z; qp.w = bfhi(qn4.y) * ect - acc.w;
                pk[hf] = pack4(qp); }
            qout[ks * 64] = (v4u){pk[0].x, pk[0].y, pk[1].x, pk[1].y}; }
        v2u* oout = (v2u*)(ws + WS_DO) + ((size_t)item * 4 + tb) * 8 * 64 + lane;
#pragma unroll
        for (int ss = 0; ss < 4; ++ss) { const int s2 = 4 * half + ss; f32x4 acc = (f32x4){0.f, 0.f, 0.f, 0.f};
#pragma unroll
            for (int kt = 0; kt < 2; ++kt) { const bf16x8 ua = *(const LAS bf16x8*)(RX + (16 * s2 + fr) * 72 + 32 * kt + 8 * fq); acc = MFMA32(ua, qk[kt], acc); }
            oout[s2 * 64] = pack4(acc); }
    }
    if (tid == 0) ((float*)(ws + WS_DD))[item] = fexp(gcs[63]);
    __syncthreads();
}

__device__ __forceinline__ void delta_scan_wave(ArgsP a, int chain, int s, const int lane) {
    unsigned char* ws = a->ws;
    const int fr = lane & 15, fq = lane >> 4;
    f32x4 S[8]; bf16x8 Sb[4];
#pragma unroll
    for (int i = 0; i < 8; ++i) S[i] = (f32x4){0.f, 0.f, 0.f, 0.f};
#pragma unroll
    for (int i = 0; i < 4; ++i) Sb[i] = zero8();
    const bf16x8* gbase = (const bf16x8*)(ws + WS_DG) + (size_t)chain * 32 * 2048 + lane;
    bf16x8 G[8][4];
#pragma unroll
    for (int rb = 0; rb < 8; ++rb)
#pragma unroll
        for (int ks = 0; ks < 4; ++ks) G[rb][ks] = gbase[(rb * 4 + ks) * 64];
#pragma unroll 1
    for (int c = 0; c < 32; ++c) {
        const int item = chain * 32 + c;
        const float d = ((const float*)(ws + WS_DD))[item];
        bf16x8* sout = (bf16x8*)(ws + WS_DS) + ((size_t)item * 8 + s) * 4 * 64 + lane;
#pragma unroll
        for (int ks = 0; ks < 4; ++ks) sout[ks * 64] = Sb[ks];
        const v2u* bin = (const v2u*)(ws + WS_DB) + ((size_t)item * 8 + s) * 8 * 64 + lane;
#pragma unroll
        for (int rb = 0; rb < 8; ++rb) { const v2u bc = bin[rb * 64]; S[rb].x = d * S[rb].x + bflo(bc.x); S[rb].y = d * S[rb].y + bfhi(bc.x); S[rb].z = d * S[rb].z + bflo(bc.y); S[rb].w = d * S[rb].w + bfhi(bc.y); }
        const bf16x8* gnext = gbase + (size_t)(c + 1 < 32 ? c + 1 : c) * 2048;
#pragma unroll
        for (int rb = 0; rb < 8; ++rb) {
#pragma unroll
            for (int ks = 0; ks < 4; ++ks) S[rb] = MFMA32(G[rb][ks], Sb[ks], S[rb]);
#pragma unroll
            for (int ks = 0; ks < 4; ++ks) G[rb][ks] = gnext[(rb * 4 + ks) * 64];
        }
#pragma unroll
        for (int ks = 0; ks < 4; ++ks) { const v2u lo = pack4(S[2 * ks]), hi = pack4(S[2 * ks + 1]); const v4u u = (v4u){lo.x, lo.y, hi.x, hi.y}; Sb[ks] = __builtin_bit_cast(bf16x8, u); }
    }
    f32x4* so = (f32x4*)(ws + WS_DF) + ((size_t)(chain * 8 + s) * 8) * 64 + lane;
#pragma unroll
    for (int rb = 0; rb < 8; ++rb) so[rb * 64] = S[rb];
}

__device__ __forceinline__ void delta_out_wave(ArgsP a, int item, int tb, const int lane) {
    unsigned char* ws = a->ws;
    const int c = item & 31, h = (item >> 5) & 7, b = item >> 8, fr = lane & 15, fq = lane >> 4;
    bf16x8 qf[4];
    const bf16x8* qin = (const bf16x8*)(ws + WS_DQ) + ((size_t)item * 4 + tb) * 4 * 64 + lane;
#pragma unroll
    for (int ks = 0; ks < 4; ++ks) qf[ks] = qin[ks * 64];
    const v2u* oin = (const v2u*)(ws + WS_DO) + ((size_t)item * 4 + tb) * 8 * 64 + lane;
    const bf16x8* sin = (const bf16x8*)(ws + WS_DS) + (size_t)item * 8 * 4 * 64 + lane;
    f32x4 o[8]; float ss = 0.f;
    v2u olv[8]; bf16x8 sfr[4][4];
#pragma unroll
    for (int s = 0; s < 8; ++s) olv[s] = oin[s * 64];
#pragma unroll
    for (int s = 0; s < 4; ++s)
#pragma unroll
        for (int ks = 0; ks < 4; ++ks) sfr[s][ks] = sin[(s * 4 + ks) * 64];
    const int row_ = b * TP + 64 * c + 16 * tb + fr;
    v2u zv[8];
#pragma unroll
    for (int s = 0; s < 8; ++s) zv[s] = *(const v2u*)((const bf16*)(ws + WS_PROJ) + (size_t)row_ * NPROJ_PAD + 4096 + h * 128 + 4 * fq + 16 * s);
#pragma unroll
    for (int grp = 0; grp < 2; ++grp) {
#pragma unroll
        for (int s4 = 0; s4 < 4; ++s4) { const int s = 4 * grp + s4; const v2u ol = olv[s]; o[s] = (f32x4){bflo(ol.x), bfhi(ol.x), bflo(ol.y), bfhi(ol.y)};
#pragma unroll
            for (int ks = 0; ks < 4; ++ks) o[s] = MFMA32(sfr[s4][ks], qf[ks], o[s]);
            ss += (o[s].x * o[s].x + o[s].y * o[s].y) + (o[s].z * o[s].z + o[s].w * o[s].w); }
        if (grp == 0) {
#pragma unroll
            for (int s4 = 0; s4 < 4; ++s4)
#pragma unroll
                for (int ks = 0; ks < 4; ++ks) sfr[s4][ks] = sin[((4 + s4) * 4 + ks) * 64]; }
    }
    ss += __shfl_xor(ss, 16); ss += __shfl_xor(ss, 32);
    const float rstd = rsqrtf(ss * (1.f / 128.f) + RMS_EPS);
    const int row = b * TP + 64 * c + 16 * tb + fr;
    const bf16* zp = (const bf16*)(ws + WS_PROJ) + (size_t)row * NPROJ_PAD + 4096 + h * 128 + 4 * fq;
    bf16* mp = (bf16*)(ws + WS_MIX) + (size_t)row * D + h * 128 + 4 * fq;
    const float* nw = a->in[I_DNORM] + 4 * fq;
#pragma unroll
    for (int s = 0; s < 8; ++s) { const v2u z = zv[s]; const f32x4 n4 = *(const f32x4*)(nw + 16 * s);
        f32x4 y; y.x = o[s].x * rstd * n4.x * siluf(bflo(z.x)); y.y = o[s].y * rstd * n4.y * siluf(bfhi(z.x)); y.z = o[s].z * rstd * n4.z * siluf(bflo(z.y)); y.w = o[s].w * rstd * n4.w * siluf(bfhi(z.y));
        *(v2u*)(mp + 16 * s) = pack4(y); }
}


__device__ __forceinline__ float wave_incl_sum(float v, int lane) {
#pragma unroll
    for (int o = 1; o < 64; o <<= 1) { const float u = __shfl_up(v, o); if (lane >= o) v += u; }
    return v;
}
__device__ __forceinline__ float wave_incl_max(float v, int lane) {
#pragma unroll
    for (int o = 1; o < 64; o <<= 1) { const float u = __shfl_up(v, o); if (lane >= o) v = fmaxf(v, u); }
    return v;
}
__device__ __forceinline__ float wave_max(float v) {
#pragma unroll
    for (int o = 1; o < 64; o <<= 1) v = fmaxf(v, __shfl_xor(v, o));
    return v;
}
__device__ __forceinline__ void mlstm_scan_item(ArgsP a, LAS unsigned char* lds, int chain, int vs, const int tid) {
    const int lane = tid & 63, w = __builtin_amdgcn_readfirstlane(tid >> 6), fr = lane & 15, fq = lane >> 4;
    const int b = chain >> 3, h = chain & 7, row0 = b * TP;
    unsigned char* ws = a->ws;
    const bf16* proj = (const bf16*)(ws + WS_PROJ); const float* gates = (const float*)(ws + WS_GATES);
    LAS bf16* KT = (LAS bf16*)lds;
    LAS bf16* VT = (LAS bf16*)(lds + 36864);
    LAS float* wls = (LAS float*)(lds + 46080);
    const float big = a->in[I_BIG][h], bfg = a->in[I_BFG][h];
    const bf16* kptr = proj + (size_t)(row0 + lane) * NPROJ_PAD + 1024 + h * 128 + 16 * w;
    const bf16* vptr = proj + (size_t)(row0 + lane) * NPROJ_PAD + 2048 + h * 256 + 32 * vs + 8 * (w & 3);
    const float* gptr = gates + (size_t)(row0 + lane) * 16 + h;
    f32x4 acc[2]; acc[0] = (f32x4){0.f, 0.f, 0.f, 0.f}; acc[1] = acc[0];
    float nst = 0.f, m = 0.f;
    v4u kq[2][2], vq[2]; float gi[2], gf[2];
#define ML_LOAD(set, c_) do { const size_t ro = (size_t)(c_) * 64 * NPROJ_PAD; kq[set][0] = *(const v4u*)(kptr + ro); kq[set][1] = *(const v4u*)(kptr + ro + 8); \
        if (w < 4) vq[set] = *(const v4u*)(vptr + ro); gi[set] = gptr[(size_t)(c_) * 64 * 16]; gf[set] = gptr[(size_t)(c_) * 64 * 16 + 8]; } while (0)
#define ML_STEP(set, c_) do { const int item = chain * 32 + (c_); \
        const float ig = gi[set] + big, lf = logsigf(gf[set] + bfg); \
        const float bcum = wave_incl_sum(lf, lane), blast = __shfl(bcum, 63), gend = blast - bcum + ig; \
        const float mnew = fmaxf(blast + m, wave_max(gend)), sc = fexp(blast + m - mnew), wv = fexp(gend - mnew) * 0.08838834764831845f; \
        LAS bf16* kt = KT + (set) * 9216; LAS bf16* vt = VT + (set) * 2304; \
        _Pragma("unroll") for (int i = 0; i < 2; ++i) { const unsigned uu[4] = {kq[set][i].x, kq[set][i].y, kq[set][i].z, kq[set][i].w}; const int kr = 8 * (2 * w + i); \
            _Pragma("unroll") for (int e = 0; e < 4; ++e) { kt[(kr + 2 * e) * 72 + lane] = (bf16)(uu[e] & 0xffffu); kt[(kr + 2 * e + 1) * 72 + lane] = (bf16)(uu[e] >> 16); } } \
        if (w < 4) { const unsigned uu[4] = {vq[set].x, vq[set].y, vq[set].z, vq[set].w}; \
            _Pragma("unroll") for (int e = 0; e < 4; ++e) { vt[(8 * w + 2 * e) * 72 + lane] = (bf16)f2bf(bflo(uu[e]) * wv); vt[(8 * w + 2 * e + 1) * 72 + lane] = (bf16)f2bf(bfhi(uu[e]) * wv); } } \
        if (w == 0) wls[(set) * 64 + lane] = wv; \
        if ((c_) + 2 < 32) ML_LOAD(set, (c_) + 2); \
        if (vs == 0 && tid == 0) ((float*)(ws + WS_MM))[item] = m; \
        __syncthreads(); \
        _Pragma("unroll") for (int vb = 0; vb < 2; ++vb) { *(v2u*)((bf16*)(ws + WS_MC) + ((size_t)item * 256 + 32 * vs + 16 * vb + fr) * 128 + 16 * w + 4 * fq) = pack4(acc[vb]); } \
        if (vs == 0 && tid < 128) { ((float*)(ws + WS_MN))[(size_t)item * 128 + tid] = nst; float sn = 0.f; \
            _Pragma("unroll") for (int s8 = 0; s8 < 8; ++s8) { const v4u kk = *(const LAS v4u*)(kt + tid * 72 + 8 * s8); const LAS float* wl = wls + (set) * 64 + 8 * s8; \
                sn += bflo(kk.x) * wl[0] + bfhi(kk.x) * wl[1] + bflo(kk.y) * wl[2] + bfhi(kk.y) * wl[3] + bflo(kk.z) * wl[4] + bfhi(kk.z) * wl[5] + bflo(kk.w) * wl[6] + bfhi(kk.w) * wl[7]; } \
            nst = sc * nst + sn; } \
        _Pragma("unroll") for (int vb = 0; vb < 2; ++vb) { acc[vb] = acc[vb] * sc; \
            _Pragma("unroll") for (int kt2 = 0; kt2 < 2; ++kt2) { const bf16x8 af = *(const LAS bf16x8*)(kt + (16 * w + fr) * 72 + 32 * kt2 + 8 * fq), bfv = *(const LAS bf16x8*)(vt + (16 * vb + fr) * 72 + 32 * kt2 + 8 * fq); \
                acc[vb] = MFMA32(af, bfv, acc[vb]); } } \
        m = mnew; } while (0)
    ML_LOAD(0, 0); ML_LOAD(1, 1);
#pragma unroll 1
    for (int c2 = 0; c2 < 32; c2 += 2) { ML_STEP(0, c2); ML_STEP(1, c2 + 1); }
#undef ML_LOAD
#undef ML_STEP
#pragma unroll
    for (int vb = 0; vb < 2; ++vb) *(f32x4*)(a->out + O_MCP + ((size_t)chain * 256 + 32 * vs + 16 * vb + fr) * 128 + 16 * w + 4 * fq) = acc[vb];
    if (vs == 0) { if (tid < 128) a->out[O_MNP + (size_t)chain * 128 + tid] = nst; if (tid == 0) a->out[O_MMP + chain] = m; }
    __syncthreads();
}

__device__ __forceinline__ void mlstm_out_item(ArgsP a, LAS unsigned char* lds, int item, const int tid) {
    const int c = item & 31, h = (item >> 5) & 7, b = item >> 8, row0 = b * TP + 64 * c;
    const int lane = tid & 63, w = __builtin_amdgcn_readfirstlane(tid >> 6), fr = lane & 15, fq = lane >> 4;
    unsigned char* ws = a->ws;
    const bf16* proj = (const bf16*)(ws + WS_PROJ); const float* gates = (const float*)(ws + WS_GATES);
    LAS bf16* VT = (LAS bf16*)lds;
    LAS float* ssq = (LAS float*)(lds + 36864);
    const int tb = w & 3, half = w >> 2, t = 16 * tb + fr;
    v4u vu[4];
#pragma unroll
    for (int i = 0; i < 4; ++i) vu[i] = *(const v4u*)(proj + (size_t)(row0 + lane) * NPROJ_PAD + 2048 + h * 256 + 8 * (w + 8 * i));
    v4u qu[4]; f32x4 nv[4][2];
#pragma unroll
    for (int ks = 0; ks < 4; ++ks) { qu[ks] = *(const v4u*)(proj + (size_t)(row0 + t) * NPROJ_PAD + h * 128 + 32 * ks + 8 * fq);
        const float* np = (const float*)(ws + WS_MN) + (size_t)item * 128 + 32 * ks + 8 * fq; nv[ks][0] = *(const f32x4*)np; nv[ks][1] = *(const f32x4*)(np + 4); }
    v4u kfr[4][4];
#pragma unroll
    for (int sb = 0; sb < 4; ++sb) if (sb <= tb) {
#pragma unroll
        for (int ks = 0; ks < 4; ++ks) kfr[sb][ks] = *(const v4u*)(proj + (size_t)(row0 + 16 * sb + fr) * NPROJ_PAD + 1024 + h * 128 + 32 * ks + 8 * fq); }
    const float mc = ((const float*)(ws + WS_MM))[item];
    float av, Mt, et, em;
    { const float ig = gates[(size_t)(row0 + lane) * 16 + h] + a->in[I_BIG][h], lf = logsigf(gates[(size_t)(row0 + lane) * 16 + 8 + h] + a->in[I_BFG][h]);
      const float bcum = wave_incl_sum(lf, lane); av = ig - bcum; Mt = fmaxf(mc, wave_incl_max(av, lane)); et = fexp(mc - Mt); em = fexp(-(bcum + Mt)); }
#pragma unroll
    for (int i = 0; i < 4; ++i) { const unsigned uu[4] = {vu[i].x, vu[i].y, vu[i].z, vu[i].w}; const int vr = 8 * (w + 8 * i);
#pragma unroll
        for (int e = 0; e < 4; ++e) { VT[(vr + 2 * e) * 72 + lane] = (bf16)(uu[e] & 0xffffu); VT[(vr + 2 * e + 1) * 72 + lane] = (bf16)(uu[e] >> 16); } }
    bf16x8 qf[4]; float qn = 0.f;
#pragma unroll
    for (int ks = 0; ks < 4; ++ks) { const v4u u = qu[ks]; qf[ks] = __builtin_bit_cast(bf16x8, u); const f32x4 n0 = nv[ks][0], n1 = nv[ks][1];
        qn += bflo(u.x) * n0.x + bfhi(u.x) * n0.y + bflo(u.y) * n0.z + bfhi(u.y) * n0.w + bflo(u.z) * n1.x + bfhi(u.z) * n1.y + bflo(u.w) * n1.z + bfhi(u.w) * n1.w; }
    qn += __shfl_xor(qn, 16); qn += __shfl_xor(qn, 32);
    const float Mtt = __shfl(Mt, t), ett = __shfl(et, t), emt = __shfl(em, t);
    const bf16* cs = (const bf16*)(ws + WS_MC) + (size_t)item * 256 * 128;
    v2u smp[4]; float rowsum = 0.f;
#pragma unroll
    for (int sb = 0; sb < 4; ++sb) { smp[sb] = (v2u){0u, 0u};
        if (sb <= tb) { f32x4 qk = (f32x4){0.f, 0.f, 0.f, 0.f};
#pragma unroll
            for (int ks = 0; ks < 4; ++ks) qk = MFMA32(__builtin_bit_cast(bf16x8, kfr[sb][ks]), qf[ks], qk);
            f32x4 sm;
#pragma unroll
            for (int j = 0; j < 4; ++j) { const int s = 16 * sb + 4 * fq + j; const float as = __shfl(av, s); sm[j] = (s <= t) ? qk[j] * 0.08838834764831845f * fexp(as - Mtt) : 0.f; rowsum += sm[j]; }
            smp[sb] = pack4(sm); } }
    rowsum += __shfl_xor(rowsum, 16); rowsum += __shfl_xor(rowsum, 32);
    const float hden = 1.f / fmaxf(fabsf(ett * qn + rowsum), emt);
    const v4u s0u = (v4u){smp[0].x, smp[0].y, smp[1].x, smp[1].y}, s1u = (v4u){smp[2].x, smp[2].y, smp[3].x, smp[3].y};
    const bf16x8 sf0 = __builtin_bit_cast(bf16x8, s0u), sf1 = __builtin_bit_cast(bf16x8, s1u);
    v4u cfr[4][4];
#pragma unroll
    for (int g4 = 0; g4 < 4; ++g4)
#pragma unroll
        for (int ks = 0; ks < 4; ++ks) cfr[g4][ks] = *(const v4u*)(cs + (size_t)(128 * half + 16 * g4 + fr) * 128 + 32 * ks + 8 * fq);
    __syncthreads();
    f32x4 hv[8]; float ss = 0.f;
#pragma unroll
    for (int grp = 0; grp < 2; ++grp) {
      f32x4 accs[4];
#pragma unroll
      for (int g4 = 0; g4 < 4; ++g4) { f32x4 acc = (f32x4){0.f, 0.f, 0.f, 0.f};
#pragma unroll
          for (int ks = 0; ks < 4; ++ks) acc = MFMA32(__builtin_bit_cast(bf16x8, cfr[g4][ks]), qf[ks], acc);
          accs[g4] = acc * ett; }
      if (grp == 0) {
#pragma unroll
          for (int g4 = 0; g4 < 4; ++g4)
#pragma unroll
              for (int ks = 0; ks < 4; ++ks) cfr[g4][ks] = *(const v4u*)(cs + (size_t)(128 * half + 64 + 16 * g4 + fr) * 128 + 32 * ks + 8 * fq); }
#pragma unroll
      for (int g4 = 0; g4 < 4; ++g4) { const int vb = 4 * grp + g4, vrow = 128 * half + 16 * vb + fr; f32x4 acc = accs[g4];
        { const v2u a0 = *(const LAS v2u*)(VT + vrow * 72 + 4 * fq), a1 = *(const LAS v2u*)(VT + vrow * 72 + 16 + 4 * fq); const v4u au = (v4u){a0.x, a0.y, a1.x, a1.y}; acc = MFMA32(__builtin_bit_cast(bf16x8, au), sf0, acc); }
        { const v2u a0 = *(const LAS v2u*)(VT + vrow * 72 + 32 + 4 * fq), a1 = *(const LAS v2u*)(VT + vrow * 72 + 48 + 4 * fq); const v4u au = (v4u){a0.x, a0.y, a1.x, a1.y}; acc = MFMA32(__builtin_bit_cast(bf16x8, au), sf1, acc); }
        hv[vb] = acc * hden; ss += (hv[vb].x * hv[vb].x + hv[vb].y * hv[vb].y) + (hv[vb].z * hv[vb].z + hv[vb].w * hv[vb].w); }
    }
    ss += __shfl_xor(ss, 16); ss += __shfl_xor(ss, 32);
    if (fq == 0) ssq[half * 64 + t] = ss;
    __syncthreads();
    const float rstd = rsqrtf((ssq[t] + ssq[64 + t]) * (1.f / 256.f) + RMS_EPS);
    const bf16* op = proj + (size_t)(row0 + t) * NPROJ_PAD + 4096 + h * 256 + 128 * half + 4 * fq;
    bf16* mp = (bf16*)(ws + WS_MIX) + (size_t)(row0 + t) * D + h * 256 + 128 * half + 4 * fq;
    const float* nw = a->in[I_MNORM] + h * 256 + 128 * half + 4 * fq;
    v2u opr[8];
#pragma unroll
    for (int vb = 0; vb < 8; ++vb) opr[vb] = *(const v2u*)(op + 16 * vb);
#pragma unroll
    for (int vb = 0; vb < 8; ++vb) { const v2u o = opr[vb]; const f32x4 n4 = *(const f32x4*)(nw + 16 * vb);
        f32x4 y; y.x = hv[vb].x * rstd * n4.x * sigm(bflo(o.x)); y.y = hv[vb].y * rstd * n4.y * sigm(bfhi(o.x)); y.z = hv[vb].z * rstd * n4.z * sigm(bflo(o.y)); y.w = hv[vb].w * rstd * n4.w * sigm(bfhi(o.y));
        *(v2u*)(mp + 16 * vb) = pack4(y); }
    __syncthreads();
}


__device__ __forceinline__ void mlstm_sample_load(ArgsP a, int j, const int tid, f32x4 (&cst)[2][4][2]) {
    const int lane = tid & 63, w = __builtin_amdgcn_readfirstlane(tid >> 6), fr = lane & 15, fq = lane >> 4;
    const float* C0 = a->in[I_SMC] + (size_t)j * 32768;
#pragma unroll
    for (int vb = 0; vb < 2; ++vb)
#pragma unroll
        for (int ksp = 0; ksp < 4; ++ksp) { const float* cp = C0 + (size_t)(32 * w + 16 * vb + fr) * 128 + 32 * ksp + 4 * fq; cst[vb][ksp][0] = __builtin_nontemporal_load((const f32x4*)cp); cst[vb][ksp][1] = __builtin_nontemporal_load((const f32x4*)(cp + 16)); }
}
__device__ __forceinline__ void mlstm_sample_item(ArgsP a, LAS unsigned char* lds, int j, const int tid, const f32x4 (&cst)[2][4][2]) {
    const int b = j >> 3, h = j & 7, row0 = MP + b * TS;
    const int lane = tid & 63, w = __builtin_amdgcn_readfirstlane(tid >> 6), fr = lane & 15, fq = lane >> 4;
    unsigned char* ws = a->ws;
    const bf16* proj = (const bf16*)(ws + WS_PROJ); const float* gates = (const float*)(ws + WS_GATES);
    float* Cout = a->out + O_MCS + (size_t)j * 32768;
    LAS float* qs = (LAS float*)lds;
    LAS float* ks = qs + 512;
    LAS float* vs = ks + 512;
    LAS float* gs = vs + 1024;
    LAS float* qkr = gs + 8;
    LAS float* qnl = qkr + 16;
    LAS float* hbuf = qnl + 8;
#pragma unroll
    for (int tok = 0; tok < 4; ++tok) { const bf16* pr = proj + (size_t)(row0 + tok) * NPROJ_PAD;
        if (tid < 128) qs[tok * 128 + tid] = bf2f(pr[h * 128 + tid]); else if (tid < 256) ks[tok * 128 + tid - 128] = bf2f(pr[1024 + h * 128 + (tid - 128)]) * 0.08838834764831845f; else vs[tok * 256 + tid - 256] = bf2f(pr[2048 + h * 256 + (tid - 256)]); }
    if (tid < 4) { gs[tid * 2] = gates[(size_t)(row0 + tid) * 16 + h] + a->in[I_BIG][h]; gs[tid * 2 + 1] = gates[(size_t)(row0 + tid) * 16 + 8 + h] + a->in[I_BFG][h]; }
    const float n0a = a->in[I_SMN][(size_t)j * 128 + lane], n0b = a->in[I_SMN][(size_t)j * 128 + 64 + lane];
    const float m0 = a->in[I_SMM][j];
    __syncthreads();
#pragma unroll
    for (int i = 0; i < 2; ++i) { const int p = 2 * w + i, t = p >> 2, sx = p & 3; const float d = wave_sum(qs[t * 128 + lane] * ks[sx * 128 + lane] + qs[t * 128 + 64 + lane] * ks[sx * 128 + 64 + lane]); if (lane == 0) qkr[p] = d; }
    if (w < 4) { const float d = wave_sum(qs[w * 128 + lane] * n0a + qs[w * 128 + 64 + lane] * n0b); if (lane == 0) qnl[w] = d; }
    float bc[4], ig[4], mt[4], m = m0, bsum = 0.f;
#pragma unroll
    for (int t = 0; t < 4; ++t) { ig[t] = gs[t * 2]; const float lf = logsigf(gs[t * 2 + 1]); bsum += lf; bc[t] = bsum; m = fmaxf(lf + m, ig[t]); mt[t] = m; }
    const float scf = fexp(bc[3] + m0 - mt[3]);
    float wsf[4], et[4];
#pragma unroll
    for (int t = 0; t < 4; ++t) { wsf[t] = fexp(bc[3] - bc[t] + ig[t] - mt[3]); et[t] = fexp(bc[t] + m0 - mt[t]); }
    __syncthreads();
    float S[4][4], hden[4];
#pragma unroll
    for (int t = 0; t < 4; ++t) { float den = et[t] * qnl[t];
#pragma unroll
        for (int sx = 0; sx < 4; ++sx) { S[t][sx] = (sx <= t) ? qkr[t * 4 + sx] * fexp(bc[t] - bc[sx] + ig[sx] - mt[t]) : 0.f; den += S[t][sx]; }
        hden[t] = 1.f / fmaxf(fabsf(den), fexp(-mt[t])); }
    bf16x8 qa[4];
#pragma unroll
    for (int ksp = 0; ksp < 4; ++ksp) { v4u u = (v4u){0u, 0u, 0u, 0u};
        if (fr < 4) { const f32x4 x0 = *(const LAS f32x4*)(qs + fr * 128 + 32 * ksp + 4 * fq), x1 = *(const LAS f32x4*)(qs + fr * 128 + 32 * ksp + 16 + 4 * fq); u.x = pk2(x0.x, x0.y); u.y = pk2(x0.z, x0.w); u.z = pk2(x1.x, x1.y); u.w = pk2(x1.z, x1.w); }
        qa[ksp] = __builtin_bit_cast(bf16x8, u); }
#pragma unroll
    for (int vb = 0; vb < 2; ++vb) { const int v = 32 * w + 16 * vb + fr;
        float vw[4];
#pragma unroll
        for (int sx = 0; sx < 4; ++sx) vw[sx] = vs[sx * 256 + v] * wsf[sx];
        f32x4 dacc = (f32x4){0.f, 0.f, 0.f, 0.f};
#pragma unroll
        for (int ksp = 0; ksp < 4; ++ksp) { const f32x4 c0 = cst[vb][ksp][0], c1 = cst[vb][ksp][1];
            v4u u; u.x = pk2(c0.x, c0.y); u.y = pk2(c0.z, c0.w); u.z = pk2(c1.x, c1.y); u.w = pk2(c1.z, c1.w);
            dacc = MFMA32(qa[ksp], __builtin_bit_cast(bf16x8, u), dacc);
            f32x4 n0v = c0 * scf, n1v = c1 * scf;
#pragma unroll
            for (int sx = 0; sx < 4; ++sx) { const f32x4 k0 = *(const LAS f32x4*)(ks + sx * 128 + 32 * ksp + 4 * fq), k1 = *(const LAS f32x4*)(ks + sx * 128 + 32 * ksp + 16 + 4 * fq); n0v = n0v + k0 * vw[sx]; n1v = n1v + k1 * vw[sx]; }
            float* op = Cout + (size_t)v * 128 + 32 * ksp + 4 * fq; __builtin_nontemporal_store(n0v, (f32x4*)op); __builtin_nontemporal_store(n1v, (f32x4*)(op + 16)); }
        if (fq == 0) {
#pragma unroll
            for (int t = 0; t < 4; ++t) { float num = et[t] * dacc[t];
#pragma unroll
                for (int sx = 0; sx < 4; ++sx) num += S[t][sx] * vs[sx * 256 + v];
                hbuf[t * 256 + v] = num * hden[t]; } }
    }
    if (tid < 128) { float nn = scf * a->in[I_SMN][(size_t)j * 128 + tid];
#pragma unroll
        for (int sx = 0; sx < 4; ++sx) nn += wsf[sx] * ks[sx * 128 + tid];
        a->out[O_MNS + (size_t)j * 128 + tid] = nn; }
    if (tid == 0) a->out[O_MMS + j] = mt[3];
    __syncthreads();
    if (w < 4) { const int tok = w, row = row0 + tok; float hv[4]; float ss = 0.f;
#pragma unroll
        for (int i = 0; i < 4; ++i) { hv[i] = hbuf[tok * 256 + i * 64 + lane]; ss += hv[i] * hv[i]; }
        const float rstd = rsqrtf(wave_sum(ss) * (1.f / 256.f) + RMS_EPS);
        const float* nw = a->in[I_MNORM] + h * 256; bf16* mix = (bf16*)(ws + WS_MIX);
#pragma unroll
        for (int i = 0; i < 4; ++i) { const int vi = i * 64 + lane; const float op = bf2f(proj[(size_t)row * NPROJ_PAD + 4096 + h * 256 + vi]);
            mix[(size_t)row * D + h * 256 + vi] = (bf16)f2bf(hv[i] * rstd * nw[vi] * sigm(op)); } }
    __syncthreads();
}

__device__ __forceinline__ void phase_mixer_even(ArgsP a, LAS unsigned char* lds, int vcu, int G, const int tid) {
#pragma unroll 1
    for (int r = 0; r < 1 + (PROBE_SUB & 1); ++r)
#pragma unroll 1
    for (int it = vcu; it < 1024; it += G) delta_prep_item(a, lds, it, tid);
#pragma unroll 1
    for (int r = 0; r < 1 + ((PROBE_SUB >> 1) & 1); ++r)
#pragma unroll 1
    for (int it = vcu; it < 1024; it += G) lru_prep_item(a, lds, it, tid);
#pragma unroll 1
    for (int r = 0; r < 1 + ((PROBE_SUB >> 2) & 1); ++r)
#pragma unroll 1
    for (int j = vcu; j < 1024; j += G) { const int b = j >> 3, hn = j & 7; delta_rec_item(a, lds, MP + b * TS, TS, hn, a->in[I_SCONV] + (size_t)b * 3 * 4096, a->in[I_SDELTA] + (size_t)j * 16384, a->out + O_DELTAS + (size_t)j * 16384, tid); }
#pragma unroll 1
    for (int r = 0; r < 1 + ((PROBE_SUB >> 3) & 1); ++r)
#pragma unroll 1
    for (int j = vcu; j < 1024; j += G) { const int b = j >> 3, hn = j & 7; lru_rec_item(a, lds, MP + b * TS, TS, hn, a->in[I_SCONV] + (size_t)b * 3 * 4096, a->in[I_SLRU] + (size_t)b * 1024, a->out + O_LRUS + (size_t)b * 1024, tid); }
    const bf16* proj = (const bf16*)(a->ws + WS_PROJ);
    const int npieces = (BP + BS) * 3 * 512;
    for (int i = vcu * NTHR + tid; i < npieces; i += G * NTHR) {
        const int c8 = i & 511, rj = i >> 9, j = rj % 3, b = rj / 3;
        const bf16* src; float* dst;
        if (b < BP) { src = proj + (size_t)(b * TP + TP - 3 + j) * NPROJ_PAD + 8 * c8; dst = a->out + O_CONVP + (size_t)(b * 3 + j) * 4096 + 8 * c8; }
        else { const int bs = b - BP; src = proj + (size_t)(MP + bs * TS + 1 + j) * NPROJ_PAD + 8 * c8; dst = a->out + O_CONVS + (size_t)(bs * 3 + j) * 4096 + 8 * c8; }
        const v4u u = *(const v4u*)src;
        *(f32x4*)dst = (f32x4){bflo(u.x), bfhi(u.x), bflo(u.y), bfhi(u.y)}; *(f32x4*)(dst + 4) = (f32x4){bflo(u.z), bfhi(u.z), bflo(u.w), bfhi(u.w)};
    }
}
__device__ __forceinline__ void phase_mixer_even_b(ArgsP a, LAS unsigned char* lds, int vcu, int G, const int tid) {
    const int w = __builtin_amdgcn_readfirstlane(tid >> 6);
    if (w == 0) { for (int it = vcu; it < 256; it += G) delta_scan_wave(a, it >> 3, it & 7, tid & 63); }
    else { LAS float* scr = (LAS float*)(lds + w * 16384);
        convert_range(a, scr, cv::R_IN0, cv::R_SCAN, vcu * 7 + (w - 1), G * 7, tid & 63); }
}
__device__ __forceinline__ void phase_mixer_even_c(ArgsP a, LAS unsigned char* lds, int vcu, int G, const int tid) {
    const int w = tid >> 6;
#pragma unroll 1
    for (int it = vcu; it < 512; it += G) delta_out_wave(a, 2 * it + (w >> 2), w & 3, tid & 63);
#pragma unroll 1
    for (int it = vcu; it < 1024; it += G) lru_out_item(a, lds, it, tid);
    for (int chain = vcu; chain < 32; chain += G) {
        const f32x4* src = (const f32x4*)(a->ws + WS_DF) + (size_t)chain * 4096; float* dst = a->out + O_DELTAP + (size_t)chain * 16384;
        f32x4 v[8];
#pragma unroll
        for (int i = 0; i < 8; ++i) v[i] = src[tid + 512 * i];
#pragma unroll
        for (int i = 0; i < 8; ++i) { const int idx = tid + 512 * i, ln = idx & 63, rb = (idx >> 6) & 7, s8 = idx >> 9; const int dk0 = 16 * rb + 4 * (ln >> 4), dv = 16 * s8 + (ln & 15);
            dst[(size_t)(dk0 + 0) * 128 + dv] = v[i].x; dst[(size_t)(dk0 + 1) * 128 + dv] = v[i].y; dst[(size_t)(dk0 + 2) * 128 + dv] = v[i].z; dst[(size_t)(dk0 + 3) * 128 + dv] = v[i].w; }
    }
}
__device__ __forceinline__ void phase_mixer_odd(ArgsP a, LAS unsigned char* lds, int vcu, int G, const int tid) {
#pragma unroll 1
    for (int r = 0; r < 1 + ((PROBE_SUB >> 4) & 1); ++r)
#pragma unroll 1
    for (int it = vcu; it < 256; it += G) mlstm_scan_item(a, lds, it >> 3, it & 7, tid);
#pragma unroll 1
    for (int r = 0; r < 1 + ((PROBE_SUB >> 5) & 1); ++r)
    {
        f32x4 cA[2][4][2], cB[2][4][2]; int j = vcu;
        if (j < 1024) { mlstm_sample_load(a, j, tid, cA);
#pragma unroll 1
            for (;;) {
                const int jB = j + G; const bool hasB = jB < 1024;
                if (hasB) mlstm_sample_load(a, jB, tid, cB);
                mlstm_sample_item(a, lds, j, tid, cA);
                if (!hasB) break;
                j = jB + G; const bool hasA = j < 1024;
                if (hasA) mlstm_sample_load(a, j, tid, cA);
                mlstm_sample_item(a, lds, jB, tid, cB);
                if (!hasA) break;
            } }
    }
}
__device__ __forceinline__ void phase_mixer_odd_b(ArgsP a, LAS unsigned char* lds, int vcu, int G, const int tid) {
#pragma unroll 1
    for (int it = vcu; it < 1024; it += G) mlstm_out_item(a, lds, it, tid);
}

__device__ __forceinline__ void phase_ln(const bf16* VB, const float* ST, const float* p1, const bf16* resid, const float* g, const float* bta, bf16* dst, LAS unsigned char* lds, int vcu, int G, const int tid) {
    const int lane = tid & 63, w = __builtin_amdgcn_readfirstlane(tid >> 6), gw = vcu * NWAVES + w, NGW = G * NWAVES;
    {
        LAS float* red = (LAS float*)lds;
        for (int r0 = 2 * vcu; r0 < MS; r0 += 2 * G) {
            const int r = r0 + (w >> 2), q = w & 3, col = 512 * q + 8 * lane; const size_t off = (size_t)(MP + r) * D + col;
            const float* q1 = p1 + (size_t)r * D + col;
            f32x4 x0 = *(const f32x4*)q1, x1 = *(const f32x4*)(q1 + 4);
#pragma unroll
            for (int ch = 1; ch < 16; ++ch) { x0 = x0 + *(const f32x4*)(q1 + (size_t)ch * 512 * D); x1 = x1 + *(const f32x4*)(q1 + (size_t)ch * 512 * D + 4); }
            const v4u rr = *(const v4u*)(resid + off);
            float v[8] = {x0.x + DN_ALPHA * bflo(rr.x), x0.y + DN_ALPHA * bfhi(rr.x), x0.z + DN_ALPHA * bflo(rr.y), x0.w + DN_ALPHA * bfhi(rr.y),
                          x1.x + DN_ALPHA * bflo(rr.z), x1.y + DN_ALPHA * bfhi(rr.z), x1.z + DN_ALPHA * bflo(rr.w), x1.w + DN_ALPHA * bfhi(rr.w)};
            float s = 0.f, ss = 0.f;
#pragma unroll
            for (int i = 0; i < 8; ++i) { s += v[i]; ss += v[i] * v[i]; }
            s = wave_sum(s); ss = wave_sum(ss);
            if (lane == 0) { red[w * 2] = s; red[w * 2 + 1] = ss; }
            __syncthreads();
            const int wb = (w >> 2) * 4; s = (red[wb * 2] + red[wb * 2 + 2]) + (red[wb * 2 + 4] + red[wb * 2 + 6]); ss = (red[wb * 2 + 1] + red[wb * 2 + 3]) + (red[wb * 2 + 5] + red[wb * 2 + 7]);
            const float mean = s * (1.f / D), rstd = rsqrtf(fmaxf(ss * (1.f / D) - mean * mean, 0.f) + LN_EPS);
            const f32x4 g0 = *(const f32x4*)(g + col), g1 = *(const f32x4*)(g + col + 4), b0 = *(const f32x4*)(bta + col), b1 = *(const f32x4*)(bta + col + 4);
            v4u o; o.x = pk2((v[0] - mean) * rstd * g0.x + b0.x, (v[1] - mean) * rstd * g0.y + b0.y); o.y = pk2((v[2] - mean) * rstd * g0.z + b0.z, (v[3] - mean) * rstd * g0.w + b0.w);
            o.z = pk2((v[4] - mean) * rstd * g1.x + b1.x, (v[5] - mean) * rstd * g1.y + b1.y); o.w = pk2((v[6] - mean) * rstd * g1.z + b1.z, (v[7] - mean) * rstd * g1.w + b1.w);
            *(v4u*)(dst + off) = o;
            __syncthreads();
        }
    }
    for (int m0 = gw; m0 < MP; m0 += 4 * NGW) {
        v4u vv[4][4]; float s[4], ss[4];
#pragma unroll
        for (int i = 0; i < 4; ++i) { const int m = m0 + i * NGW; s[i] = 0.f; ss[i] = 0.f;
            if (m < MP) { if (lane < 32) { const float* sp = ST + (((size_t)(lane >> 2) * M + m) * 4 + (lane & 3)) * 2; s[i] = sp[0]; ss[i] = sp[1]; }
#pragma unroll
                for (int j = 0; j < 4; ++j) vv[i][j] = *(const v4u*)(VB + (size_t)m * D + j * 512 + lane * 8); } }
#pragma unroll
        for (int i = 0; i < 4; ++i) { const int m = m0 + i * NGW;
            if (m < MP) { const float st = wave_sum(s[i]), sst = wave_sum(ss[i]);
                const float mean = st * (1.f / D), rstd = rsqrtf(fmaxf(sst * (1.f / D) - mean * mean, 0.f) + LN_EPS);
#pragma unroll
                for (int j = 0; j < 4; ++j) { const int col = j * 512 + lane * 8; const v4u v = vv[i][j];
                    const f32x4 g0 = *(const f32x4*)(g + col), g1 = *(const f32x4*)(g + col + 4), b0 = *(const f32x4*)(bta + col), b1 = *(const f32x4*)(bta + col + 4);
                    v4u o; o.x = pk2((bflo(v.x) - mean) * rstd * g0.x + b0.x, (bfhi(v.x) - mean) * rstd * g0.y + b0.y); o.y = pk2((bflo(v.y) - mean) * rstd * g0.z + b0.z, (bfhi(v.y) - mean) * rstd * g0.w + b0.w);
                    o.z = pk2((bflo(v.z) - mean) * rstd * g1.x + b1.x, (bfhi(v.z) - mean) * rstd * g1.y + b1.y); o.w = pk2((bflo(v.w) - mean) * rstd * g1.z + b1.z, (bfhi(v.w) - mean) * rstd * g1.w + b1.w);
                    *(v4u*)(dst + (size_t)m * D + col) = o; } } }
    }
}
__device__ __forceinline__ void phase_combine(const float* p1, const bf16* h2, const bf16* pw, bf16* xb, float* outf, int vcu, int G, const int tid) {
    const int lane = tid & 63, w = tid >> 6;
    for (int r0 = 2 * vcu; r0 < MS; r0 += 2 * G) {
        const int r = r0 + (w >> 2), q = w & 3, col = 512 * q + 8 * lane; const size_t off = (size_t)(MP + r) * D + col;
        const float* q1 = p1 + (size_t)r * D + col;
        f32x4 x0 = *(const f32x4*)q1, x1 = *(const f32x4*)(q1 + 4);
#pragma unroll
        for (int ch = 1; ch < 16; ++ch) { x0 = x0 + *(const f32x4*)(q1 + (size_t)ch * 512 * D); x1 = x1 + *(const f32x4*)(q1 + (size_t)ch * 512 * D + 4); }
        const v4u hh = *(const v4u*)(h2 + off), pp = *(const v4u*)(pw + off);
        f32x4 o0, o1;
        o0.x = bflo(hh.x) + sigm(x0.x) * bflo(pp.x); o0.y = bfhi(hh.x) + sigm(x0.y) * bfhi(pp.x); o0.z = bflo(hh.y) + sigm(x0.z) * bflo(pp.y); o0.w = bfhi(hh.y) + sigm(x0.w) * bfhi(pp.y);
        o1.x = bflo(hh.z) + sigm(x1.x) * bflo(pp.z); o1.y = bfhi(hh.z) + sigm(x1.y) * bfhi(pp.z); o1.z = bflo(hh.w) + sigm(x1.z) * bflo(pp.w); o1.w = bfhi(hh.w) + sigm(x1.w) * bfhi(pp.w);
        v4u ob; ob.x = pk2(o0.x, o0.y); ob.y = pk2(o0.z, o0.w); ob.z = pk2(o1.x, o1.y); ob.w = pk2(o1.z, o1.w); *(v4u*)(xb + off) = ob;
        if (outf) { *(f32x4*)(outf + off) = o0; *(f32x4*)(outf + off + 4) = o1; }
    }
}

constexpr int N_PHASES = 22;
enum { OP_INPROJ = 0, OP_MIXA, OP_MIXB, OP_MIXC, OP_OUTPROJ, OP_LN1, OP_UP, OP_DOWN, OP_LN2, OP_GATE, OP_COMBINE };
enum { GK_LN = 0, GK_BF16 = 1, GK_SQRELU = 2, GK_COMB = 3 };
__global__ void __launch_bounds__(NTHR, 2) mk_fwd(Args a_in) {
    extern __shared__ __attribute__((aligned(16))) unsigned char lds_raw[];
    LAS unsigned char* lds = (LAS unsigned char*)lds_raw;
    ArgsP kp = (ArgsP)__builtin_amdgcn_kernarg_segment_ptr();
    const int lo = a_in.ph_lo, hi = a_in.ph_hi;
    int wv0; { const int wtmp = (int)threadIdx.x >> 6; asm volatile("s_nop 4\n\tv_readfirstlane_b32 %0, %1\n\ts_nop 4" : "=s"(wv0) : "v"(wtmp)); }
#if MK_N_LAUNCHES == 1
    volatile LAS unsigned* xst = (volatile LAS unsigned*)(lds + LDS_CTL_OFF);
    if (threadIdx.x < 2) xst[threadIdx.x] = 0u;
    __syncthreads();
    XcdBarrier bar = xcd_barrier_post((unsigned*)(a_in.ws + WS_CTL) + 4096, xst);
#endif
    int p = lo; asm volatile("" : "+s"(p));
#pragma unroll 1
    for (; p < hi; ) {
      int nrep = 1;
      if (PROBE_MASK) { const int L_ = p <= 11 ? 0 : 1; const int q_ = p == 0 ? -1 : (L_ == 0 ? p - 1 : (p - 12 < 3 ? p - 12 : p - 11));
        int grp; if (p == 0) grp = 0; else if (q_ == OP_INPROJ || q_ == OP_UP) grp = 1; else if (q_ == OP_OUTPROJ || q_ == OP_DOWN || q_ == OP_GATE) grp = 2; else if (q_ == OP_LN1 || q_ == OP_LN2 || q_ == OP_COMBINE) grp = 3; else grp = (L_ == 0) ? 4 : 5;
        if ((PROBE_MASK >> grp) & 1) nrep = 2; }
      if (p == PROBE_P) nrep = 2;
#pragma unroll 1
      for (int rep = 0; rep < nrep; ++rep) {
        int pp = p; asm volatile("" : "+s"(pp));
        int wvs = wv0; asm volatile("" : "+s"(wvs));
        unsigned ones = ~0u; asm volatile("" : "+s"(ones));
        int tid = (wvs << 6) | (int)__builtin_amdgcn_mbcnt_hi(ones, __builtin_amdgcn_mbcnt_lo(ones, 0u)); asm volatile("" : "+v"(tid));
        int bx = blockIdx.x; asm volatile("" : "+s"(bx));
        int G = gridDim.x; asm volatile("" : "+s"(G));
        ArgsP a = kp; asm volatile("" : "+s"(a));
#define MK_VCU ((G % 8 == 0) ? (bx % 8) * (G / 8) + bx / 8 : bx)
#define MK_WAVE (__builtin_amdgcn_readfirstlane(tid >> 6))
#define MK_GW (MK_VCU * NWAVES + MK_WAVE)
#define MK_NGW (G * NWAVES)
#define MK_LANE (tid & 63)
        unsigned char* ws = a->ws;
        if (pp == 0) {
phase_convert(a, lds, MK_GW, MK_NGW, MK_WAVE, MK_LANE); }
        else {
            const int L = pp <= 11 ? 0 : 1; const int q = L == 0 ? pp - 1 : (pp - 12 < 3 ? pp - 12 : pp - 11);
            bf16* xb = (bf16*)(ws + WS_XB); bf16* mixb = (bf16*)(ws + WS_MIX); bf16* hb = (bf16*)(ws + WS_H); bf16* h2b = (bf16*)(ws + WS_H2); bf16* pwb = (bf16*)(ws + WS_PW);
            bf16* projb = (bf16*)(ws + WS_PROJ); bf16* upb = (bf16*)(ws + WS_PROJ);
            bf16* vbb = (bf16*)(ws + WS_PART0); float* stb = (float*)(ws + WS_PART0 + 34 * MiB); float* part1 = (float*)(ws + WS_PART1); float* gatesb = (float*)(ws + WS_GATES);
            if (q == OP_MIXA) { if (L == 0) phase_mixer_even(a, lds, MK_VCU, G, tid); else phase_mixer_odd(a, lds, MK_VCU, G, tid); }
            else if (q == OP_MIXB) { if (L == 0) phase_mixer_even_b(a, lds, MK_VCU, G, tid); else phase_mixer_odd_b(a, lds, MK_VCU, G, tid); }
            else if (q == OP_MIXC) { phase_mixer_even_c(a, lds, MK_VCU, G, tid); }
            else if (q == OP_LN1) phase_ln(vbb, stb, part1, xb, a->in[I_LN1G] + L * D, a->in[I_LN1B] + L * D, hb, lds, MK_VCU, G, tid);
            else if (q == OP_LN2) phase_ln(vbb, stb, part1, hb, a->in[I_LN2G] + L * D, a->in[I_LN2B] + L * D, h2b, lds, MK_VCU, G, tid);
            else if (q == OP_COMBINE) phase_combine(part1, h2b, pwb, xb, L == 1 ? a->out + O_Y : nullptr, MK_VCU, G, tid);
            else {
                for (int sub = 0; sub < (q == OP_INPROJ ? 2 : 1); ++sub) {
                    const bf16* A; const bf16* Bt; int N, K, kind; void* out = nullptr; float* gp = nullptr; const bf16* resid = nullptr; int corder = bx, gorder = G;
                    const int busy_in = ((M / 256) * (NPROJ_PAD / 256)) % 256;
                    if (q == OP_INPROJ && sub == 0) { A = xb; Bt = (const bf16*)(ws + (L == 0 ? WS_WINE : WS_WINO)); N = NPROJ_PAD; K = D; kind = GK_BF16; out = projb; gp = gatesb; }
                    else if (q == OP_INPROJ) { A = (const bf16*)(ws + WS_PB) + (size_t)L * M * PLE; Bt = (const bf16*)(ws + WS_WPLE) + (size_t)L * PLE * D; N = D; K = PLE; kind = GK_BF16; out = pwb;
                        gorder = G - busy_in; corder = (bx >= busy_in) ? bx - busy_in : 1 << 20; }
                    else if (q == OP_OUTPROJ) { A = mixb; Bt = (const bf16*)(ws + (L == 0 ? WS_WOUTE : WS_WOUTO)); N = D; K = D; kind = GK_LN; resid = xb; }
                    else if (q == OP_UP) { A = hb; Bt = (const bf16*)(ws + WS_WUP) + (size_t)L * D * FF; N = FF; K = D; kind = GK_SQRELU; out = upb; }
                    else if (q == OP_DOWN) { A = upb; Bt = (const bf16*)(ws + WS_WDOWN) + (size_t)L * D * FF; N = D; K = FF; kind = GK_LN; resid = hb; }
                    else { A = h2b; Bt = (const bf16*)(ws + WS_WGATE) + (size_t)L * D * D; N = D; K = D; kind = GK_COMB; }
                    pg8::Gemm g{A, Bt, M, N, K};
                    if (kind == GK_LN) { pg8::MainSplit SK; SK.init(K, MK_VCU); pg8::EpiLnStat E{vbb, stb, resid, part1, N, M, DN_ALPHA}; pg8::gemm_phase<pg8::EpiLnStat, pg8::MainSplit, true, true>(lds, g, SK, E, tid); }
                    else if (kind == GK_COMB) { pg8::MainSplit SK; SK.init(K, MK_VCU); pg8::EpiCombine E{h2b, pwb, xb, L == 1 ? a->out + O_Y : nullptr, part1, N}; pg8::gemm_phase<pg8::EpiCombine, pg8::MainSplit, true, true>(lds, g, SK, E, tid); }
                    else if (kind == GK_BF16) { pg8::StaticOrder S; S.init(M, N, K, gorder, corder); pg8::EpiBf16<0> E{(bf16*)out, N, gp, 24}; pg8::gemm_phase<pg8::EpiBf16<0>, pg8::StaticOrder, true, true>(lds, g, S, E, tid);}
                    else { pg8::StaticOrder S; S.init(M, N, K, G, corder); pg8::EpiBf16<1> E{(bf16*)out, N, nullptr, -1}; pg8::gemm_phase<pg8::EpiBf16<1>, pg8::StaticOrder, true, true>(lds, g, S, E, tid);}
                }
                if (q == OP_INPROJ || q == OP_UP) {
                    const int busy = (q == OP_INPROJ) ? ((M / 256) * (NPROJ_PAD / 256)) % 256 : ((M / 256) * (FF / 256)) % 256;
                    const int first = (q == OP_INPROJ) ? (L == 0 ? 0 : cv::R_SCAN) : (L == 0 ? cv::R_IN1 : cv::R_UP0), last = (q == OP_INPROJ) ? (L == 0 ? cv::R_IN0 : cv::R_IN1) : (L == 0 ? cv::R_UP0 : cv::N_REST);
                    if (G == 256 && bx >= busy) { const int w_ = MK_WAVE; convert_range(a, (LAS float*)(lds + w_ * 16384), first, last, (bx - busy) * NWAVES + w_, (G - busy) * NWAVES, MK_LANE); }
                }
            }
        }
#if MK_N_LAUNCHES == 1
        if (p + 1 < hi || rep + 1 < nrep) xcd_barrier(bar);
#endif
      }
      asm volatile("s_add_i32 %0, %0, 1" : "+s"(p) : : "scc");
    }
}

extern "C" void kernel_launch(void* const* d_in, const int* in_sizes, int n_in, void* d_out, int out_size, void* d_ws, size_t ws_size, hipStream_t stream) {
    static int grid = 0;
    if (grid == 0) {
        if (n_in != 35 || (size_t)out_size != O_END || ws_size < WS_END) { fprintf(stderr, "kernel_launch: unexpected shapes: n_in %d out %d (want %zu) ws %zu (want %zu)\n", n_in, out_size, (size_t)O_END, ws_size, (size_t)WS_END); grid = -1; return; }
        int dev = 0, cus = 0, per_cu = 0;
        hipGetDevice(&dev); hipDeviceGetAttribute(&cus, hipDeviceAttributeMultiprocessorCount, dev);
        if (hipFuncSetAttribute((const void*)mk_fwd, hipFuncAttributeMaxDynamicSharedMemorySize, LDS_BYTES) != hipSuccess) { fprintf(stderr, "kernel_launch: hipFuncSetAttribute failed\n"); grid = -1; return; }
        if (hipOccupancyMaxActiveBlocksPerMultiprocessor(&per_cu, (const void*)mk_fwd, NTHR, LDS_BYTES) != hipSuccess || per_cu < 1) { fprintf(stderr, "kernel_launch: occupancy query says %d\n", per_cu); per_cu = 1; }
        (void)hipGetLastError();
        if (cus != 256) { fprintf(stderr, "kernel_launch: built for a 256-CU device (N = 2048 GEMM schedule), got %d\n", cus); grid = -1; return; }
        grid = cus * 1;
    }
    if (grid < 0) return;
    Args a{};
    for (int i = 0; i < 35; ++i) a.in[i] = (const float*)d_in[i];
    a.out = (float*)d_out; a.ws = (unsigned char*)d_ws;
#if MK_N_LAUNCHES == 1
    hipMemsetAsync((char*)d_ws + WS_CTL, 0, 1 * MiB, stream);
    a.ph_lo = 0; a.ph_hi = N_PHASES;
    hipLaunchKernelGGL(mk_fwd, dim3(grid), dim3(NTHR), LDS_BYTES, stream, a);
#else
    for (int p = 0; p < N_PHASES; ++p) {
        a.ph_lo = p; a.ph_hi = p + 1;
        hipLaunchKernelGGL(mk_fwd, dim3(grid), dim3(NTHR), LDS_BYTES, stream, a);
    }
#endif
}
```

Baseline: 2.592 ms.

## Use LDS-only barriers, precompute mLSTM gate scans, and specialise sample RG-LRU loop

Most __syncthreads calls become a barrier that waits only on LDS traffic, so outstanding global memory operations no longer stall each barrier. The mLSTM scan now computes all chunk gate prefix sums and maxima up front into LDS instead of doing wave scans inside every chunk step. The delta prompt chunk replaces two barriers with wave shuffles to share gate cumsums. Sample-path RG-LRU gets a dedicated loop that keeps per-block weights in registers across batch items instead of reloading them for each item. The trade-off is more register pressure, and a risk of ordering problems wherever a barrier previously also covered global-memory visibility.

After: 2.548 ms. No clear change (-1.7%).

```diff
diff --git a/kernel.hip b/kernel.hip
--- a/kernel.hip
+++ b/kernel.hip
@@ -343,6 +343,7 @@
 typedef unsigned v2u __attribute__((ext_vector_type(2)));
 typedef float f32x4 __attribute__((ext_vector_type(4)));
 #define LDS_WAIT() asm volatile("s_waitcnt lgkmcnt(0)" ::: "memory")
+#define LDS_BARRIER() do { asm volatile("s_waitcnt lgkmcnt(0)" ::: "memory"); __builtin_amdgcn_s_barrier(); asm volatile("" ::: "memory"); } while (0)
 __device__ __forceinline__ unsigned f2bf(float f) { unsigned u = __builtin_bit_cast(unsigned, f); return (u + 0x7fffu + ((u >> 16) & 1u)) >> 16; }
 __device__ __forceinline__ unsigned pk2(float lo, float hi) { return f2bf(lo) | (f2bf(hi) << 16); }
 __device__ __forceinline__ float bf2f(unsigned short b) { return __builtin_bit_cast(float, ((unsigned)b) << 16); }
@@ -364,6 +365,21 @@
     return v;
 }
 
+__device__ __forceinline__ float wave_incl_sum(float v, int lane) {
+#pragma unroll
+    for (int o = 1; o < 64; o <<= 1) { const float u = __shfl_up(v, o); if (lane >= o) v += u; }
+    return v;
+}
+__device__ __forceinline__ float wave_incl_max(float v, int lane) {
+#pragma unroll
+    for (int o = 1; o < 64; o <<= 1) { const float u = __shfl_up(v, o); if (lane >= o) v = fmaxf(v, u); }
+    return v;
+}
+__device__ __forceinline__ float wave_max(float v) {
+#pragma unroll
+    for (int o = 1; o < 64; o <<= 1) v = fmaxf(v, __shfl_xor(v, o));
+    return v;
+}
 #define XB_TMO      128
 #define XB_XCNT(j)  (256  + 64 * (j))
 #define XB_XSUB(j)  (1280 + 64 * (j))
@@ -551,11 +567,11 @@
         for (int j = 0; j < 3; ++j) { const int idx = tid + 512 * j, tok = idx / 384, chl = idx % 384, part = chl >> 7, i = chl & 127;
             const int ch = part * 1024 + h * 128 + i;
             act[tok * 384 + chl] = siluf(conv4(proj, row0, t0 + tok, ch, cstate, wconv, bconv)); }
-        __syncthreads();
+        LDS_BARRIER();
         { const int tok = wave >> 1, part = wave & 1; const float x0 = act[tok * 384 + part * 128 + lane], x1 = act[tok * 384 + part * 128 + 64 + lane];
           const float ss = wave_sum(x0 * x0 + x1 * x1); if (lane == 0) nrm[tok * 2 + part] = rsqrtf(ss + 1e-6f) * (part == 0 ? 0.08838834764831845f : 1.f); }
         if (tid < 4) { const int row = row0 + t0 + tid; const float g = -aexp * softplusf(gates[(size_t)row * 16 + h] + dtb); gb[tid * 2] = fexp(g); gb[tid * 2 + 1] = sigm(gates[(size_t)row * 16 + 8 + h]); }
-        __syncthreads();
+        LDS_BARRIER();
 #pragma unroll 1
         for (int tok = 0; tok < 4; ++tok) {
             const float eg = gb[tok * 2], beta = gb[tok * 2 + 1], nq = nrm[tok * 2], nk = nrm[tok * 2 + 1];
@@ -564,24 +580,24 @@
 #pragma unroll
             for (int i = 0; i < 32; ++i) ks += kv[i] * s[i];
             red[r * 128 + c] = ks * nk;
-            __syncthreads();
+            LDS_BARRIER();
             const float kS = red[c] + red[128 + c] + red[256 + c] + red[384 + c];
             const float vnew = beta * (act[tok * 384 + 256 + c] - eg * kS);
             float os = 0.f;
 #pragma unroll
             for (int i = 0; i < 32; ++i) { s[i] = eg * s[i] + (kv[i] * nk) * vnew; os += qv[i] * s[i]; }
             red2[r * 128 + c] = os * nq;
-            __syncthreads();
+            LDS_BARRIER();
             if (r == 0) obuf[tok * 128 + c] = red2[c] + red2[128 + c] + red2[256 + c] + red2[384 + c];
         }
-        __syncthreads();
+        LDS_BARRIER();
         if (wave < 4) { const int tok = wave, row = row0 + t0 + tok; const float o0 = obuf[tok * 128 + lane], o1 = obuf[tok * 128 + 64 + lane];
             const float rstd = rsqrtf(wave_sum(o0 * o0 + o1 * o1) * (1.f / 128.f) + RMS_EPS);
             const float* nw = a->in[I_DNORM];
             const float z0 = bf2f(proj[(size_t)row * NPROJ_PAD + 4096 + h * 128 + lane]), z1 = bf2f(proj[(size_t)row * NPROJ_PAD + 4096 + h * 128 + 64 + lane]);
             mix[(size_t)row * D + h * 128 + lane] = (bf16)f2bf(o0 * rstd * nw[lane] * siluf(z0));
             mix[(size_t)row * D + h * 128 + 64 + lane] = (bf16)f2bf(o1 * rstd * nw[64 + lane] * siluf(z1)); }
-        __syncthreads();
+        LDS_BARRIER();
     }
 #pragma unroll
     for (int i = 0; i < 32; ++i) Sout[(size_t)(32 * r + i) * 128 + c] = s[i];
@@ -600,7 +616,7 @@
 #pragma unroll 1
     for (int t0 = 0; t0 < T; t0 += 4) {
         { const int tok = tid >> 7; xr[tok * 128 + d] = conv4(proj, row0, t0 + tok, 3072 + chn, cstate, wconv, bconv); }
-        __syncthreads();
+        LDS_BARRIER();
         float ar[4] = {0.f, 0.f, 0.f, 0.f}, ai[4] = {0.f, 0.f, 0.f, 0.f};
 #pragma unroll 16
         for (int cc = 0; cc < 32; ++cc) { const int c = part * 32 + cc; const float w1 = wr[c * 128 + d], w2 = wi[c * 128 + d];
@@ -608,7 +624,7 @@
         for (int tok = 0; tok < 4; ++tok) { const float x = xr[tok * 128 + c]; ar[tok] += x * w1; ai[tok] += x * w2; } }
 #pragma unroll
         for (int tok = 0; tok < 4; ++tok) { red[((tok * 2 + 0) * 4 + part) * 128 + d] = ar[tok]; red[((tok * 2 + 1) * 4 + part) * 128 + d] = ai[tok]; }
-        __syncthreads();
+        LDS_BARRIER();
         if (part == 0) {
     #pragma unroll 1
         for (int tok = 0; tok < 4; ++tok) {
@@ -624,7 +640,7 @@
                 mix[(size_t)row * D + 1024 + chn] = (bf16)f2bf(hst * gelu_tanh(gate));
             }
         }
-        __syncthreads();
+        LDS_BARRIER();
     }
     if (part == 0) hout[chn] = hst;
 }
@@ -653,7 +669,7 @@
             if (tid < 128) val = bf2f(pr[h * 128 + tid]); else if (tid < 256) val = bf2f(pr[1024 + h * 128 + (tid - 128)]) * 0.08838834764831845f; else val = bf2f(pr[2048 + h * 256 + (tid - 256)]);
             if (tid < 128) qs[tok * 128 + tid] = val; else if (tid < 256) ks[tok * 128 + tid - 128] = val; else vs[tok * 256 + tid - 256] = val; }
         if (tid < 4) { const int row = row0 + t0 + tid; gs[tid * 2] = gates[(size_t)row * 16 + h] + big; gs[tid * 2 + 1] = gates[(size_t)row * 16 + 8 + h] + bfg; }
-        __syncthreads();
+        LDS_BARRIER();
 #pragma unroll 1
         for (int tok = 0; tok < 4; ++tok) {
             const int par = tok & 1;
@@ -666,11 +682,11 @@
             for (int i = 0; i < 64; ++i) { cst[i] = fp * cst[i] + vv * kv[i]; num += cst[i] * qv[i]; }
             red[(par * 2 + kh) * 256 + v] = num;
             if (tid < 128) { nst = fp * nst + ip * ks[tok * 128 + tid]; const float dp = wave_sum(nst * qs[tok * 128 + tid]); if (lane == 0) dred[par * 2 + wave] = dp; }
-            __syncthreads();
+            LDS_BARRIER();
             if (kh == 0) { const float nm = red[(par * 2) * 256 + v] + red[(par * 2 + 1) * 256 + v]; const float den = dred[par * 2] + dred[par * 2 + 1];
                 hbuf[tok * 256 + v] = nm / fmaxf(fabsf(den), fexp(-mnew)); }
         }
-        __syncthreads();
+        LDS_BARRIER();
         if (wave < 4) { const int tok = wave, row = row0 + t0 + tok; float hv[4]; float ss = 0.f;
 #pragma unroll
             for (int j = 0; j < 4; ++j) { hv[j] = hbuf[tok * 256 + j * 64 + lane]; ss += hv[j] * hv[j]; }
@@ -679,7 +695,7 @@
 #pragma unroll
             for (int j = 0; j < 4; ++j) { const int vi = j * 64 + lane; const float op = bf2f(proj[(size_t)row * NPROJ_PAD + 4096 + h * 256 + vi]);
                 mix[(size_t)row * D + h * 256 + vi] = (bf16)f2bf(hv[j] * rstd * nw[vi] * sigm(op)); } }
-        __syncthreads();
+        LDS_BARRIER();
     }
 #pragma unroll
     for (int i = 0; i < 64; ++i) Cout[(size_t)v * 128 + 64 * kh + i] = cst[i];
@@ -718,7 +734,7 @@
 #pragma unroll
         for (int i = 0; i < 4; ++i) *(LAS f32x4*)(xf + t * 132 + sub * 16 + 4 * i) = (f32x4){x[4 * i], x[4 * i + 1], x[4 * i + 2], x[4 * i + 3]};
     }
-    __syncthreads();
+    LDS_BARRIER();
     const bf16* wrT = (const bf16*)(ws + WS_LRUW) + (size_t)n * 16384; const bf16* wiT = wrT + 8 * 16384;
     bf16x8 br[4], bi[4];
 #pragma unroll
@@ -750,7 +766,7 @@
         Hpre = Atb * Hpre + Htb; Apre = Apre * Atb;
     }
     if (fq == 0) { float* e = (float*)(ws + WS_LRU_END) + (size_t)item * 256; e[dl] = Apre; e[128 + dl] = Hpre; }
-    __syncthreads();
+    LDS_BARRIER();
     {
         const int t = tid >> 3, sub = tid & 7;
         bf16* hl = (bf16*)(ws + WS_LRU_HL) + ((size_t)item * 64 + t) * 128 + sub * 16; bf16* pp = (bf16*)(ws + WS_LRU_P) + ((size_t)item * 64 + t) * 128 + sub * 16;
@@ -761,7 +777,7 @@
         o0.x = pk2(sp[0], sp[1]); o0.y = pk2(sp[2], sp[3]); o0.z = pk2(sp[4], sp[5]); o0.w = pk2(sp[6], sp[7]); o1.x = pk2(sp[8], sp[9]); o1.y = pk2(sp[10], sp[11]); o1.z = pk2(sp[12], sp[13]); o1.w = pk2(sp[14], sp[15]);
         *(v4u*)pp = o0; *(v4u*)(pp + 8) = o1;
     }
-    __syncthreads();
+    LDS_BARRIER();
 }
 __device__ __forceinline__ void lru_out_item(ArgsP a, LAS unsigned char* lds, int item, const int tid) {
     const int c = item & 31, n = (item >> 5) & 7, b = item >> 8;
@@ -774,7 +790,7 @@
 #pragma unroll
         for (int k = 0; k < 31; ++k) cr = hv_[k] + pv[k] * cr;
         carry[tid] = cr; }
-    __syncthreads();
+    LDS_BARRIER();
     const int t = tid >> 3, sub = tid & 7, d0 = sub * 16, row = b * TP + 64 * c + t;
     const bf16* hl = (const bf16*)(ws + WS_LRU_HL) + ((size_t)item * 64 + t) * 128 + d0; const bf16* pp = (const bf16*)(ws + WS_LRU_P) + ((size_t)item * 64 + t) * 128 + d0;
     const bf16* gp = (const bf16*)(ws + WS_PROJ) + (size_t)row * NPROJ_PAD + 5120 + n * 128 + d0;
@@ -789,7 +805,7 @@
     if (c == 31 && t == 63) { float* o = a->out + O_LRUP + (size_t)b * 1024 + n * 128 + d0;
 #pragma unroll
         for (int i = 0; i < 4; ++i) *(f32x4*)(o + 4 * i) = (f32x4){hv[4 * i], hv[4 * i + 1], hv[4 * i + 2], hv[4 * i + 3]}; }
-    __syncthreads();
+    LDS_BARRIER();
 }
 
 
@@ -844,19 +860,17 @@
     LAS float* gcs = gl + 64;
     LAS float* bet = gcs + 64;
     const int t = tid >> 3, sub = tid & 7;
+    float gc_t, glast_t, beta_t;
     {
-        if (sub == 0) { const float* gt = (const float*)(ws + WS_GATES) + (size_t)(b * TP + 64 * c + t) * 16;
-            gl[t] = -fexp(a->in[I_ALOG][h]) * softplusf(gt[h] + a->in[I_DTB][h]); bet[t] = sigm(gt[8 + h]); }
-        __syncthreads();
-        if (w == 0) { float v = gl[lane];
-#pragma unroll
-            for (int o = 1; o < 64; o <<= 1) { const float u = __shfl_up(v, o); if (lane >= o) v += u; }
-            gcs[lane] = v; }
-        __syncthreads();
+        const float* gt = (const float*)(ws + WS_GATES) + (size_t)(b * TP + 64 * c + lane) * 16;
+        const float gv = -fexp(a->in[I_ALOG][h]) * softplusf(gt[h] + a->in[I_DTB][h]), bv = sigm(gt[8 + h]);
+        const float gcv = wave_incl_sum(gv, lane);
+        if (w == 0) { gl[lane] = gv; gcs[lane] = gcv; bet[lane] = bv; }
+        gc_t = __shfl(gcv, t); glast_t = __shfl(gcv, 63); beta_t = __shfl(bv, t);
     }
     {
         const float* wconv = a->in[I_WCONV]; const float* bconv = a->in[I_BCONV];
-        const float gc = gcs[t], glast = gcs[63], beta = bet[t];
+        const float gc = gc_t, glast = glast_t, beta = beta_t;
         const float ec = fexp(gc), ed = fexp(glast - gc);
         float x[16], y[16];
         conv16_prompt(proj, wconv, bconv, b, 64 * c + t, 1024 + h * 128 + sub * 16, x);
@@ -887,7 +901,7 @@
         for (int i = 0; i < 16; ++i) x[i] = siluf(x[i]) * beta;
         st16_bf16(RX + t * 264 + sub * 16, x);
     }
-    __syncthreads();
+    LDS_BARRIER();
     {
         const int ib = w >> 1;
 #pragma unroll
@@ -905,7 +919,7 @@
                 QKd[row * 72 + col] = (bf16)f2bf(aq[j] * dec); }
         }
     }
-    __syncthreads();
+    LDS_BARRIER();
     if (w == 0) { const int blk = lane >> 4, col = lane & 15; float xi[16];
 #pragma unroll
         for (int i = 0; i < 16; ++i) { float acc = (i == col) ? 1.f : 0.f; const LAS bf16* mr = Mm + (16 * blk + i) * 72 + 16 * blk;
@@ -921,7 +935,7 @@
         for (int bb = 0; bb < 4; ++bb)
 #pragma unroll
             for (int j = 0; j < 4; ++j) rhs[cbl][bb][j] = bf2f(RX[(16 * bb + 4 * fq + j) * 264 + 32 * w + 16 * cbl + fr]);
-    __syncthreads();
+    LDS_BARRIER();
 #pragma unroll
     for (int cbl = 0; cbl < 2; ++cbl) { const int cb = 2 * w + cbl;
 #pragma unroll
@@ -942,7 +956,7 @@
             asm volatile("s_waitcnt lgkmcnt(0)" ::: "memory");
         }
     }
-    __syncthreads();
+    LDS_BARRIER();
     {
         v4u* gout = (v4u*)(ws + WS_DG) + ((size_t)item * 8 + w) * 4 * 64 + lane;
         bf16x8 kb[2];
@@ -985,7 +999,7 @@
             oout[s2 * 64] = pack4(acc); }
     }
     if (tid == 0) ((float*)(ws + WS_DD))[item] = fexp(gcs[63]);
-    __syncthreads();
+    LDS_BARRIER();
 }
 
 __device__ __forceinline__ void delta_scan_wave(ArgsP a, int chain, int s, const int lane) {
@@ -1075,21 +1089,6 @@
 }
 
 
-__device__ __forceinline__ float wave_incl_sum(float v, int lane) {
-#pragma unroll
-    for (int o = 1; o < 64; o <<= 1) { const float u = __shfl_up(v, o); if (lane >= o) v += u; }
-    return v;
-}
-__device__ __forceinline__ float wave_incl_max(float v, int lane) {
-#pragma unroll
-    for (int o = 1; o < 64; o <<= 1) { const float u = __shfl_up(v, o); if (lane >= o) v = fmaxf(v, u); }
-    return v;
-}
-__device__ __forceinline__ float wave_max(float v) {
-#pragma unroll
-    for (int o = 1; o < 64; o <<= 1) v = fmaxf(v, __shfl_xor(v, o));
-    return v;
-}
 __device__ __forceinline__ void mlstm_scan_item(ArgsP a, LAS unsigned char* lds, int chain, int vs, const int tid) {
     const int lane = tid & 63, w = __builtin_amdgcn_readfirstlane(tid >> 6), fr = lane & 15, fq = lane >> 4;
     const int b = chain >> 3, h = chain & 7, row0 = b * TP;
@@ -1098,19 +1097,29 @@
     LAS bf16* KT = (LAS bf16*)lds;
     LAS bf16* VT = (LAS bf16*)(lds + 36864);
     LAS float* wls = (LAS float*)(lds + 46080);
+    LAS float* gendA = (LAS float*)(lds + 46592);
+    LAS float* blastA = gendA + 2048;
+    LAS float* mxA = blastA + 32;
     const float big = a->in[I_BIG][h], bfg = a->in[I_BFG][h];
+    {
+        float lf4[4], ig4[4];
+#pragma unroll
+        for (int i = 0; i < 4; ++i) { const float* gp = gates + (size_t)(row0 + 64 * (w + 8 * i) + lane) * 16 + h; ig4[i] = gp[0] + big; lf4[i] = logsigf(gp[8] + bfg); }
+#pragma unroll
+        for (int i = 0; i < 4; ++i) { const float bcum = wave_incl_sum(lf4[i], lane), blast = __shfl(bcum, 63), gend = blast - bcum + ig4[i]; const float mx = wave_max(gend);
+            gendA[(w + 8 * i) * 64 + lane] = gend; if (lane == 0) { blastA[w + 8 * i] = blast; mxA[w + 8 * i] = mx; } }
+    }
+    LDS_BARRIER();
     const bf16* kptr = proj + (size_t)(row0 + lane) * NPROJ_PAD + 1024 + h * 128 + 16 * w;
     const bf16* vptr = proj + (size_t)(row0 + lane) * NPROJ_PAD + 2048 + h * 256 + 32 * vs + 8 * (w & 3);
-    const float* gptr = gates + (size_t)(row0 + lane) * 16 + h;
     f32x4 acc[2]; acc[0] = (f32x4){0.f, 0.f, 0.f, 0.f}; acc[1] = acc[0];
     float nst = 0.f, m = 0.f;
-    v4u kq[2][2], vq[2]; float gi[2], gf[2];
+    v4u kq[2][2], vq[2];
 #define ML_LOAD(set, c_) do { const size_t ro = (size_t)(c_) * 64 * NPROJ_PAD; kq[set][0] = *(const v4u*)(kptr + ro); kq[set][1] = *(const v4u*)(kptr + ro + 8); \
-        if (w < 4) vq[set] = *(const v4u*)(vptr + ro); gi[set] = gptr[(size_t)(c_) * 64 * 16]; gf[set] = gptr[(size_t)(c_) * 64 * 16 + 8]; } while (0)
+        if (w < 4) vq[set] = *(const v4u*)(vptr + ro); } while (0)
 #define ML_STEP(set, c_) do { const int item = chain * 32 + (c_); \
-        const float ig = gi[set] + big, lf = logsigf(gf[set] + bfg); \
-        const float bcum = wave_incl_sum(lf, lane), blast = __shfl(bcum, 63), gend = blast - bcum + ig; \
-        const float mnew = fmaxf(blast + m, wave_max(gend)), sc = fexp(blast + m - mnew), wv = fexp(gend - mnew) * 0.08838834764831845f; \
+        const float blast = blastA[(c_)], gend = gendA[(c_) * 64 + lane]; \
+        const float mnew = fmaxf(blast + m, mxA[(c_)]), sc = fexp(blast + m - mnew), wv = fexp(gend - mnew) * 0.08838834764831845f; \
         LAS bf16* kt = KT + (set) * 9216; LAS bf16* vt = VT + (set) * 2304; \
         _Pragma("unroll") for (int i = 0; i < 2; ++i) { const unsigned uu[4] = {kq[set][i].x, kq[set][i].y, kq[set][i].z, kq[set][i].w}; const int kr = 8 * (2 * w + i); \
             _Pragma("unroll") for (int e = 0; e < 4; ++e) { kt[(kr + 2 * e) * 72 + lane] = (bf16)(uu[e] & 0xffffu); kt[(kr + 2 * e + 1) * 72 + lane] = (bf16)(uu[e] >> 16); } } \
@@ -1119,7 +1128,7 @@
         if (w == 0) wls[(set) * 64 + lane] = wv; \
         if ((c_) + 2 < 32) ML_LOAD(set, (c_) + 2); \
         if (vs == 0 && tid == 0) ((float*)(ws + WS_MM))[item] = m; \
-        __syncthreads(); \
+        LDS_BARRIER(); \
         _Pragma("unroll") for (int vb = 0; vb < 2; ++vb) { *(v2u*)((bf16*)(ws + WS_MC) + ((size_t)item * 256 + 32 * vs + 16 * vb + fr) * 128 + 16 * w + 4 * fq) = pack4(acc[vb]); } \
         if (vs == 0 && tid < 128) { ((float*)(ws + WS_MN))[(size_t)item * 128 + tid] = nst; float sn = 0.f; \
             _Pragma("unroll") for (int s8 = 0; s8 < 8; ++s8) { const v4u kk = *(const LAS v4u*)(kt + tid * 72 + 8 * s8); const LAS float* wl = wls + (set) * 64 + 8 * s8; \
@@ -1137,7 +1146,7 @@
 #pragma unroll
     for (int vb = 0; vb < 2; ++vb) *(f32x4*)(a->out + O_MCP + ((size_t)chain * 256 + 32 * vs + 16 * vb + fr) * 128 + 16 * w + 4 * fq) = acc[vb];
     if (vs == 0) { if (tid < 128) a->out[O_MNP + (size_t)chain * 128 + tid] = nst; if (tid == 0) a->out[O_MMP + chain] = m; }
-    __syncthreads();
+    LDS_BARRIER();
 }
 
 __device__ __forceinline__ void mlstm_out_item(ArgsP a, LAS unsigned char* lds, int item, const int tid) {
@@ -1194,7 +1203,7 @@
     for (int g4 = 0; g4 < 4; ++g4)
 #pragma unroll
         for (int ks = 0; ks < 4; ++ks) cfr[g4][ks] = *(const v4u*)(cs + (size_t)(128 * half + 16 * g4 + fr) * 128 + 32 * ks + 8 * fq);
-    __syncthreads();
+    LDS_BARRIER();
     f32x4 hv[8]; float ss = 0.f;
 #pragma unroll
     for (int grp = 0; grp < 2; ++grp) {
@@ -1217,7 +1226,7 @@
     }
     ss += __shfl_xor(ss, 16); ss += __shfl_xor(ss, 32);
     if (fq == 0) ssq[half * 64 + t] = ss;
-    __syncthreads();
+    LDS_BARRIER();
     const float rstd = rsqrtf((ssq[t] + ssq[64 + t]) * (1.f / 256.f) + RMS_EPS);
     const bf16* op = proj + (size_t)(row0 + t) * NPROJ_PAD + 4096 + h * 256 + 128 * half + 4 * fq;
     bf16* mp = (bf16*)(ws + WS_MIX) + (size_t)(row0 + t) * D + h * 256 + 128 * half + 4 * fq;
@@ -1229,7 +1238,7 @@
     for (int vb = 0; vb < 8; ++vb) { const v2u o = opr[vb]; const f32x4 n4 = *(const f32x4*)(nw + 16 * vb);
         f32x4 y; y.x = hv[vb].x * rstd * n4.x * sigm(bflo(o.x)); y.y = hv[vb].y * rstd * n4.y * sigm(bfhi(o.x)); y.z = hv[vb].z * rstd * n4.z * sigm(bflo(o.y)); y.w = hv[vb].w * rstd * n4.w * sigm(bfhi(o.y));
         *(v2u*)(mp + 16 * vb) = pack4(y); }
-    __syncthreads();
+    LDS_BARRIER();
 }
 
 
@@ -1260,7 +1269,7 @@
     if (tid < 4) { gs[tid * 2] = gates[(size_t)(row0 + tid) * 16 + h] + a->in[I_BIG][h]; gs[tid * 2 + 1] = gates[(size_t)(row0 + tid) * 16 + 8 + h] + a->in[I_BFG][h]; }
     const float n0a = a->in[I_SMN][(size_t)j * 128 + lane], n0b = a->in[I_SMN][(size_t)j * 128 + 64 + lane];
     const float m0 = a->in[I_SMM][j];
-    __syncthreads();
+    LDS_BARRIER();
 #pragma unroll
     for (int i = 0; i < 2; ++i) { const int p = 2 * w + i, t = p >> 2, sx = p & 3; const float d = wave_sum(qs[t * 128 + lane] * ks[sx * 128 + lane] + qs[t * 128 + 64 + lane] * ks[sx * 128 + 64 + lane]); if (lane == 0) qkr[p] = d; }
     if (w < 4) { const float d = wave_sum(qs[w * 128 + lane] * n0a + qs[w * 128 + 64 + lane] * n0b); if (lane == 0) qnl[w] = d; }
@@ -1271,7 +1280,7 @@
     float wsf[4], et[4];
 #pragma unroll
     for (int t = 0; t < 4; ++t) { wsf[t] = fexp(bc[3] - bc[t] + ig[t] - mt[3]); et[t] = fexp(bc[t] + m0 - mt[t]); }
-    __syncthreads();
+    LDS_BARRIER();
     float S[4][4], hden[4];
 #pragma unroll
     for (int t = 0; t < 4; ++t) { float den = et[t] * qnl[t];
@@ -1309,7 +1318,7 @@
         for (int sx = 0; sx < 4; ++sx) nn += wsf[sx] * ks[sx * 128 + tid];
         a->out[O_MNS + (size_t)j * 128 + tid] = nn; }
     if (tid == 0) a->out[O_MMS + j] = mt[3];
-    __syncthreads();
+    LDS_BARRIER();
     if (w < 4) { const int tok = w, row = row0 + tok; float hv[4]; float ss = 0.f;
 #pragma unroll
         for (int i = 0; i < 4; ++i) { hv[i] = hbuf[tok * 256 + i * 64 + lane]; ss += hv[i] * hv[i]; }
@@ -1318,7 +1327,55 @@
 #pragma unroll
         for (int i = 0; i < 4; ++i) { const int vi = i * 64 + lane; const float op = bf2f(proj[(size_t)row * NPROJ_PAD + 4096 + h * 256 + vi]);
             mix[(size_t)row * D + h * 256 + vi] = (bf16)f2bf(hv[i] * rstd * nw[vi] * sigm(op)); } }
-    __syncthreads();
+    LDS_BARRIER();
+}
+
+
+__device__ __forceinline__ void lru_sample_loop(ArgsP a, LAS unsigned char* lds, int vcu, int G, const int tid) {
+    const int d = tid & 127, part = tid >> 7, n = vcu & 7, chn = n * 128 + d;
+    const bf16* proj = (const bf16*)(a->ws + WS_PROJ); bf16* mix = (bf16*)(a->ws + WS_MIX);
+    const float* wconv = a->in[I_WCONV]; const float* bconv = a->in[I_BCONV];
+    const float* wr = a->in[I_LWR] + (size_t)n * 16384; const float* wi = a->in[I_LWI] + (size_t)n * 16384;
+    LAS float* xr = (LAS float*)lds;
+    LAS float* red = xr + 512;
+    float w1[32], w2[32];
+#pragma unroll
+    for (int cc = 0; cc < 32; ++cc) { w1[cc] = wr[(part * 32 + cc) * 128 + d]; w2[cc] = wi[(part * 32 + cc) * 128 + d]; }
+    const float br = a->in[I_LBR][chn], bi = a->in[I_LBI][chn], spl = softplusf(-a->in[I_LLAM][chn]);
+#pragma unroll 1
+    for (int j = vcu; j < 1024; j += G) {
+        const int b = j >> 3, row0 = MP + b * TS; const float* cstate = a->in[I_SCONV] + (size_t)b * 3 * 4096;
+        float hst = a->in[I_SLRU][(size_t)b * 1024 + chn];
+        float gt[4];
+        if (part == 0) {
+#pragma unroll
+            for (int tok = 0; tok < 4; ++tok) gt[tok] = bf2f(proj[(size_t)(row0 + tok) * NPROJ_PAD + 5120 + chn]); }
+        { const int tok = tid >> 7; xr[tok * 128 + d] = conv4(proj, row0, tok, 3072 + chn, cstate, wconv, bconv); }
+        LDS_BARRIER();
+        float ar[4] = {0.f, 0.f, 0.f, 0.f}, ai[4] = {0.f, 0.f, 0.f, 0.f};
+#pragma unroll
+        for (int cc = 0; cc < 32; ++cc) { const int c = part * 32 + cc;
+#pragma unroll
+            for (int tok = 0; tok < 4; ++tok) { const float x = xr[tok * 128 + c]; ar[tok] += x * w1[cc]; ai[tok] += x * w2[cc]; } }
+#pragma unroll
+        for (int tok = 0; tok < 4; ++tok) { red[((tok * 2 + 0) * 4 + part) * 128 + d] = ar[tok]; red[((tok * 2 + 1) * 4 + part) * 128 + d] = ai[tok]; }
+        LDS_BARRIER();
+        if (part == 0) {
+#pragma unroll
+            for (int tok = 0; tok < 4; ++tok) {
+                float rp = br, ip = bi;
+#pragma unroll
+                for (int p = 0; p < 4; ++p) { rp += red[((tok * 2 + 0) * 4 + p) * 128 + d]; ip += red[((tok * 2 + 1) * 4 + p) * 128 + d]; }
+                const float log_a = -8.f * sigm(rp) * spl;
+                const float av = fexp(log_a);
+                const float bx = sqrtf(neg_expm1(2.f * log_a)) * sigm(ip) * xr[tok * 128 + d];
+                hst = av * hst + bx;
+                mix[(size_t)(row0 + tok) * D + 1024 + chn] = (bf16)f2bf(hst * gelu_tanh(gt[tok]));
+            }
+            a->out[O_LRUS + (size_t)b * 1024 + chn] = hst;
+        }
+        LDS_BARRIER();
+    }
 }
 
 __device__ __forceinline__ void phase_mixer_even(ArgsP a, LAS unsigned char* lds, int vcu, int G, const int tid) {
@@ -1336,8 +1393,7 @@
     for (int j = vcu; j < 1024; j += G) { const int b = j >> 3, hn = j & 7; delta_rec_item(a, lds, MP + b * TS, TS, hn, a->in[I_SCONV] + (size_t)b * 3 * 4096, a->in[I_SDELTA] + (size_t)j * 16384, a->out + O_DELTAS + (size_t)j * 16384, tid); }
 #pragma unroll 1
     for (int r = 0; r < 1 + ((PROBE_SUB >> 3) & 1); ++r)
-#pragma unroll 1
-    for (int j = vcu; j < 1024; j += G) { const int b = j >> 3, hn = j & 7; lru_rec_item(a, lds, MP + b * TS, TS, hn, a->in[I_SCONV] + (size_t)b * 3 * 4096, a->in[I_SLRU] + (size_t)b * 1024, a->out + O_LRUS + (size_t)b * 1024, tid); }
+    lru_sample_loop(a, lds, vcu, G, tid);
     const bf16* proj = (const bf16*)(a->ws + WS_PROJ);
     const int npieces = (BP + BS) * 3 * 512;
     for (int i = vcu * NTHR + tid; i < npieces; i += G * NTHR) {
@@ -1417,14 +1473,14 @@
             for (int i = 0; i < 8; ++i) { s += v[i]; ss += v[i] * v[i]; }
             s = wave_sum(s); ss = wave_sum(ss);
             if (lane == 0) { red[w * 2] = s; red[w * 2 + 1] = ss; }
-            __syncthreads();
+            LDS_BARRIER();
             const int wb = (w >> 2) * 4; s = (red[wb * 2] + red[wb * 2 + 2]) + (red[wb * 2 + 4] + red[wb * 2 + 6]); ss = (red[wb * 2 + 1] + red[wb * 2 + 3]) + (red[wb * 2 + 5] + red[wb * 2 + 7]);
             const float mean = s * (1.f / D), rstd = rsqrtf(fmaxf(ss * (1.f / D) - mean * mean, 0.f) + LN_EPS);
             const f32x4 g0 = *(const f32x4*)(g + col), g1 = *(const f32x4*)(g + col + 4), b0 = *(const f32x4*)(bta + col), b1 = *(const f32x4*)(bta + col + 4);
             v4u o; o.x = pk2((v[0] - mean) * rstd * g0.x + b0.x, (v[1] - mean) * rstd * g0.y + b0.y); o.y = pk2((v[2] - mean) * rstd * g0.z + b0.z, (v[3] - mean) * rstd * g0.w + b0.w);
             o.z = pk2((v[4] - mean) * rstd * g1.x + b1.x, (v[5] - mean) * rstd * g1.y + b1.y); o.w = pk2((v[6] - mean) * rstd * g1.z + b1.z, (v[7] - mean) * rstd * g1.w + b1.w);
             *(v4u*)(dst + off) = o;
-            __syncthreads();
+            LDS_BARRIER();
         }
     }
     for (int m0 = gw; m0 < MP; m0 += 4 * NGW) {
```
